# Kernel tuning notes

Measured on AMD Instinct MI355X. Metric: run time of the kernel, lower is better.

## Reference

```python
"""Two-layer hybrid decoder trunk.

Each layer has three pre-RMSNorm residual sub-layers:
  1. parallel head-group token mixer (Hymba-style): one combined input projection whose
     columns are partitioned among three mixers, all reading the same normalised input:
       A) stick-breaking attention (8 heads x 64, strictly causal, no positional encoding)
       B) chunked spatial-gating MLP (gMLP SGU, 4 channel groups x 64, causal 128x128 per chunk)
       C) gated linear attention (GLA, 4 heads, dk=32, dv=64, low-rank data-dependent gate)
     the three group outputs are concatenated (512+256+256 = 1024) into one output projection.
  2. cross-attention (4 heads) into 256 fixed memory tokens.
  3. PEER product-key expert retrieval FFN (16384 single-neuron experts, 8 heads, top-16).
A final RMSNorm is applied to the residual stream.

Inputs : x (BATCH, SEQ, D_MODEL) float32, mem (BATCH, 256, D_MODEL) float32, per-layer
         parameters stacked on a leading DEPTH axis.
Output : (BATCH, SEQ, D_MODEL)
"""
import jax, jax.numpy as jnp
from jax import lax
import numpy as np

D_MODEL = 1024
BATCH = 16
SEQ = 2048
DEPTH = 2

N_MEM = 256
EPS = 1e-6

SB_HEADS = 8
SB_HEAD_DIM = 64
SB_WIDTH = SB_HEADS * SB_HEAD_DIM
SB_BLOCK = 128
SG_GROUPS = 4
SG_GROUP_DIM = 64
SG_WIDTH = SG_GROUPS * SG_GROUP_DIM
SG_CHUNK = 128
GLA_HEADS = 4
GLA_DK = 32
GLA_DV = 64
GLA_KEY_WIDTH = GLA_HEADS * GLA_DK
GLA_WIDTH = GLA_HEADS * GLA_DV
GLA_GATE_RANK = 16
GLA_TAU = 16.0
GLA_CHUNK = 128

MIX_WIDTH = SB_WIDTH + SG_WIDTH + GLA_WIDTH
IN_SPLITS = [SB_WIDTH, SB_WIDTH, SB_WIDTH,
             SG_WIDTH, SG_WIDTH,
             GLA_KEY_WIDTH, GLA_KEY_WIDTH,
             GLA_WIDTH, GLA_WIDTH,
             GLA_GATE_RANK]
IN_WIDTH = sum(IN_SPLITS)

X_HEADS = 4
X_HEAD_DIM = D_MODEL // X_HEADS

PEER_HEADS = 8
PEER_KEYS = 128
PEER_N = PEER_KEYS * PEER_KEYS
PEER_DQ = 128
PEER_TOPK = 16
PEER_TOKENS = 128


def rmsnorm(x, gain):
    xf = x.astype(jnp.float32)
    y = xf * lax.rsqrt(jnp.mean(xf * xf, axis=-1, keepdims=True) + EPS)
    return (y * gain.astype(jnp.float32)).astype(x.dtype)


def stick_breaking_attention(q, k, v):
    S = q.shape[2]
    scale = SB_HEAD_DIM ** -0.5
    outs = []
    for start in range(0, S, SB_BLOCK):
        end = start + SB_BLOCK
        kb, vb = k[:, :, :end], v[:, :, :end]
        z = jnp.einsum('bhtd,bhsd->bhts', q[:, :, start:end], kb).astype(jnp.float32) * scale
        t_pos = start + jnp.arange(SB_BLOCK)[:, None]
        s_pos = jnp.arange(end)[None, :]
        mask = s_pos < t_pos
        log_not = jnp.where(mask, jax.nn.log_sigmoid(-z), 0.0)
        later = lax.cumsum(log_not, axis=3, reverse=True) - log_not
        w = jnp.where(mask, jnp.exp(jax.nn.log_sigmoid(z) + later), 0.0)
        outs.append(jnp.einsum('bhts,bhsd->bhtd', w.astype(vb.dtype), vb))
    return jnp.concatenate(outs, axis=2)


def spatial_gating(u, v, v_gain, w_s, b_s):
    B, S, _ = u.shape
    u = jax.nn.gelu(u)
    v = rmsnorm(jax.nn.gelu(v), v_gain)
    v = v.reshape(B, S // SG_CHUNK, SG_CHUNK, SG_GROUPS, SG_GROUP_DIM)
    causal = jnp.tril(jnp.ones((SG_CHUNK, SG_CHUNK), dtype=bool))
    w = jnp.where(causal, w_s, jnp.zeros_like(w_s))
    mixed = jnp.einsum('gts,bcsgd->bctgd', w, v) + b_s.T[:, :, None]
    return u * mixed.reshape(B, S, SG_WIDTH)


def gated_linear_attention(q, k, v, log_a):
    B, H, S, dk = q.shape
    dv = v.shape[-1]
    n = S // GLA_CHUNK

    def chunks(t):
        t = t.astype(jnp.float32).reshape(B, H, n, GLA_CHUNK, t.shape[-1])
        return jnp.moveaxis(t, 2, 0)

    qc = chunks(q) * dk ** -0.5
    kc, vc, gc = chunks(k), chunks(v), chunks(log_a)
    causal = jnp.tril(jnp.ones((GLA_CHUNK, GLA_CHUNK), dtype=bool))[:, :, None]

    def step(state, inp):
        qi, ki, vi, gi = inp
        b = jnp.cumsum(gi, axis=2)
        o_inter = jnp.einsum('bhtk,bhkv->bhtv', qi * jnp.exp(b), state)
        diff = b[:, :, :, None, :] - b[:, :, None, :, :]
        decay = jnp.exp(jnp.where(causal, diff, -jnp.inf))
        scores = jnp.einsum('bhtk,bhsk,bhtsk->bhts', qi, ki, decay)
        o_intra = jnp.einsum('bhts,bhsv->bhtv', scores, vi)
        b_end = b[:, :, -1:, :]
        state = (jnp.exp(b_end[:, :, 0, :, None]) * state
                 + jnp.einsum('bhsk,bhsv->bhkv', ki * jnp.exp(b_end - b), vi))
        return state, o_inter + o_intra

    state0 = jnp.zeros((B, H, dk, dv), jnp.float32)
    _, o = lax.scan(step, state0, (qc, kc, vc, gc))
    o = jnp.moveaxis(o, 0, 2).reshape(B, H, S, dv)
    return o.astype(v.dtype)


def hybrid_mixer(h, w_in, sg_v_gain, sg_w_spatial, sg_b_spatial,
                 gla_w_gate, gla_b_gate, gla_out_gain, w_out):
    B, S, _ = h.shape
    proj = h @ w_in
    offsets = np.cumsum(IN_SPLITS)[:-1].tolist()
    sb_q, sb_k, sb_v, sg_u, sg_v, g_q, g_k, g_v, g_o, g_a = jnp.split(proj, offsets, axis=-1)

    def heads(t, n_heads):
        return t.reshape(B, S, n_heads, -1).transpose(0, 2, 1, 3)

    y_sb = stick_breaking_attention(heads(sb_q, SB_HEADS), heads(sb_k, SB_HEADS), heads(sb_v, SB_HEADS))
    y_sb = y_sb.transpose(0, 2, 1, 3).reshape(B, S, SB_WIDTH)

    y_sg = spatial_gating(sg_u, sg_v, sg_v_gain, sg_w_spatial, sg_b_spatial)

    log_a = jax.nn.log_sigmoid((g_a @ gla_w_gate + gla_b_gate).astype(jnp.float32)) / GLA_TAU
    y_gla = gated_linear_attention(heads(g_q, GLA_HEADS), heads(g_k, GLA_HEADS),
                                   heads(g_v, GLA_HEADS), heads(log_a, GLA_HEADS))
    y_gla = y_gla.transpose(0, 2, 1, 3)
    y_gla = rmsnorm(y_gla, gla_out_gain.reshape(GLA_HEADS, GLA_DV)).reshape(B, S, GLA_WIDTH)
    y_gla = y_gla * jax.nn.silu(g_o)

    return jnp.concatenate([y_sb, y_sg, y_gla], axis=-1) @ w_out


def memory_cross_attention(h, mem, mem_gain, w_q, w_kv, w_o):
    B, S, D = h.shape
    m = rmsnorm(mem, mem_gain)
    q = (h @ w_q).reshape(B, S, X_HEADS, X_HEAD_DIM)
    k, v = jnp.split(m @ w_kv, 2, axis=-1)
    k = k.reshape(B, -1, X_HEADS, X_HEAD_DIM)
    v = v.reshape(B, -1, X_HEADS, X_HEAD_DIM)
    s = jnp.einsum('bthd,bmhd->bhtm', q, k).astype(jnp.float32) * X_HEAD_DIM ** -0.5
    p = jax.nn.softmax(s, axis=-1).astype(v.dtype)
    o = jnp.einsum('bhtm,bmhd->bthd', p, v).reshape(B, S, D)
    return o @ w_o


def peer_ffn(h, w_q, sub_keys, expert_u, expert_v):
    B, S, D = h.shape
    tokens = h.reshape(-1, PEER_TOKENS, D)

    def block(xt):
        T = xt.shape[0]
        q = (xt @ w_q).reshape(T, PEER_HEADS, 2, PEER_DQ // 2)
        scores = jnp.einsum('thpd,hpnd->thpn', q, sub_keys).astype(jnp.float32)
        s_top, i_top = lax.top_k(scores, PEER_TOPK)
        cand = s_top[:, :, 0, :, None] + s_top[:, :, 1, None, :]
        cand_idx = i_top[:, :, 0, :, None] * PEER_KEYS + i_top[:, :, 1, None, :]
        c_s, c_i = lax.top_k(cand.reshape(T, PEER_HEADS, -1), PEER_TOPK)
        idx = jnp.take_along_axis(cand_idx.reshape(T, PEER_HEADS, -1), c_i, axis=-1)
        g = jax.nn.softmax(c_s, axis=-1).astype(xt.dtype)
        act = jax.nn.gelu(jnp.einsum('td,thkd->thk', xt, expert_u[idx]))
        return jnp.einsum('thk,thkd->td', g * act, expert_v[idx])

    return lax.map(block, tokens).reshape(B, S, D)


def setup_inputs(seed: int = 0) -> dict:
    key = jax.random.key(seed)
    ks = jax.random.split(key, 22)
    L, D = DEPTH, D_MODEL

    def nrm(k, shape, scale):
        return jax.random.normal(k, shape, jnp.float32) * scale

    def gain(k, shape):
        return 1.0 + 0.05 * jax.random.normal(k, shape, jnp.float32)

    return {
        'x': nrm(ks[0], (BATCH, SEQ, D), 1.0),
        'mem': nrm(ks[1], (BATCH, N_MEM, D), 1.0),
        'norm_mix': gain(ks[2], (L, D)),
        'w_in': nrm(ks[3], (L, D, IN_WIDTH), D ** -0.5),
        'sg_v_gain': gain(ks[4], (L, SG_WIDTH)),
        'sg_w_spatial': nrm(ks[5], (L, SG_GROUPS, SG_CHUNK, SG_CHUNK), SG_CHUNK ** -0.5),
        'sg_b_spatial': gain(ks[6], (L, SG_GROUPS, SG_CHUNK)),
        'gla_w_gate': nrm(ks[7], (L, GLA_GATE_RANK, GLA_KEY_WIDTH), GLA_GATE_RANK ** -0.5),
        'gla_b_gate': gain(ks[8], (L, GLA_KEY_WIDTH)),
        'gla_out_gain': gain(ks[9], (L, GLA_WIDTH)),
        'w_out': nrm(ks[10], (L, MIX_WIDTH, D), MIX_WIDTH ** -0.5),
        'norm_mem': gain(ks[11], (L, D)),
        'mem_gain': gain(ks[12], (L, D)),
        'w_cq': nrm(ks[13], (L, D, D), D ** -0.5),
        'w_ckv': nrm(ks[14], (L, D, 2 * D), D ** -0.5),
        'w_co': nrm(ks[15], (L, D, D), D ** -0.5),
        'norm_ffn': gain(ks[16], (L, D)),
        'peer_w_q': nrm(ks[17], (L, D, PEER_HEADS * PEER_DQ), D ** -0.5),
        'peer_sub_keys': nrm(ks[18], (L, PEER_HEADS, 2, PEER_KEYS, PEER_DQ // 2), (PEER_DQ // 2) ** -0.5),
        'peer_u': nrm(ks[19], (L, PEER_N, D), D ** -0.5),
        'peer_v': nrm(ks[20], (L, PEER_N, D), (PEER_HEADS * PEER_TOPK) ** -0.5),
        'final_gain': gain(ks[21], (D,)),
    }


def reference(x, mem, norm_mix, w_in, sg_v_gain, sg_w_spatial, sg_b_spatial,
              gla_w_gate, gla_b_gate, gla_out_gain, w_out, norm_mem, mem_gain,
              w_cq, w_ckv, w_co, norm_ffn, peer_w_q, peer_sub_keys, peer_u, peer_v,
              final_gain):
    for l in range(DEPTH):
        h = rmsnorm(x, norm_mix[l])
        x = x + hybrid_mixer(h, w_in[l], sg_v_gain[l], sg_w_spatial[l], sg_b_spatial[l],
                             gla_w_gate[l], gla_b_gate[l], gla_out_gain[l], w_out[l])
        h = rmsnorm(x, norm_mem[l])
        x = x + memory_cross_attention(h, mem, mem_gain[l], w_cq[l], w_ckv[l], w_co[l])
        h = rmsnorm(x, norm_ffn[l])
        x = x + peer_ffn(h, peer_w_q[l], peer_sub_keys[l], peer_u[l], peer_v[l])
    return rmsnorm(x, final_gain)
```

## Files before the change

### kernel.hip

```cpp
#include <hip/hip_runtime.h>
#include <hip/hip_cooperative_groups.h>
#include <cstdio>
#include <cstdint>
#include <cmath>
namespace cg = cooperative_groups;

#ifndef PHMASK
#define PHMASK 0xFFFF
#endif
#define EN(n) (((PHMASK) >> (n)) & 1)
#ifndef PROBE_REP_K
#define PROBE_REP_K (-2)
#endif
#ifndef MK_ONE_LAUNCH
#define MK_ONE_LAUNCH 1
#endif

#define LAS __attribute__((address_space(3)))
typedef unsigned short bf16_t;
typedef short bf16x8 __attribute__((ext_vector_type(8)));
typedef short s16x4 __attribute__((ext_vector_type(4)));
typedef short v4i16_t __attribute__((ext_vector_type(4)));
typedef float f32x4 __attribute__((ext_vector_type(4)));
typedef float f32x2 __attribute__((ext_vector_type(2)));
typedef float f32x16 __attribute__((ext_vector_type(16)));
typedef unsigned u32x4 __attribute__((ext_vector_type(4)));
typedef unsigned u32x2 __attribute__((ext_vector_type(2)));
typedef __bf16 bf16x2_t __attribute__((ext_vector_type(2)));
#define DI __device__ __forceinline__
#define MFMA32(a, b, c) __builtin_amdgcn_mfma_f32_32x32x16_bf16((a), (b), (c), 0, 0, 0)

constexpr int BATCH = 16, SEQ = 2048, DM = 1024, MTOK = BATCH * SEQ, DEPTH = 2;
constexpr int NMEM = 256, MMEM = BATCH * NMEM;
constexpr int INW = 2832, LDP = 2944, NPROJ = 3072;
constexpr int C_SBQ = 0, C_SBK = 512, C_SBV = 1024, C_SGU = 1536, C_SGV = 1792, C_GQ = 2048, C_GK = 2176, C_GV = 2304, C_GO = 2560, C_GA = 2816;
constexpr float EPS = 1e-6f;
constexpr float LOG2E = 1.4426950408889634f;

constexpr size_t MiB = 1u << 20;
constexpr size_t WS_CTL = 0;
constexpr size_t WS_SUBK = 1 * MiB;
constexpr size_t WS_WSP = WS_SUBK + 512 * 1024;
constexpr size_t WS_RSTDM = WS_WSP + 256 * 1024;
constexpr size_t WS_SS = 2 * MiB;
constexpr size_t WS_W = 8 * MiB;
constexpr size_t W_IN = 0, W_OUT = 6 * MiB, W_CQ = 8 * MiB, W_CKV = 10 * MiB, W_CO = 14 * MiB, W_PQ = 16 * MiB, W_LAYER = 18 * MiB;
constexpr size_t WS_MEMB = 44 * MiB;
constexpr size_t WS_KMEM = 52 * MiB;
constexpr size_t WS_TAB = 84 * MiB;
constexpr size_t WS_XB = 148 * MiB;
constexpr size_t WS_YCAT = 212 * MiB;
constexpr size_t WS_PROJ = 276 * MiB;
constexpr size_t WS_GKV = 460 * MiB;
constexpr size_t WS_GD = 468 * MiB;
constexpr size_t WS_END = 469 * MiB;

DI unsigned cvtpk(float lo, float hi) { f32x2 v = {lo, hi}; bf16x2_t b = __builtin_convertvector(v, bf16x2_t); return __builtin_bit_cast(unsigned, b); }
DI bf16_t cvt1(float v) { return (bf16_t)(cvtpk(v, 0.f) & 0xffffu); }
DI float bf2f(unsigned short b) { return __uint_as_float((unsigned)b << 16); }
DI float bflo(unsigned w) { return __uint_as_float(w << 16); }
DI float bfhi(unsigned w) { return __uint_as_float(w & 0xffff0000u); }
DI int crow(int r, int hi) { return (r & 3) + 8 * (r >> 2) + 4 * hi; }
DI float fexp2(float x) { return __builtin_amdgcn_exp2f(x); }
DI float flog2(float x) { return __builtin_amdgcn_logf(x); }
DI float frcp(float x) { return __builtin_amdgcn_rcpf(x); }
DI float gelu_tanh(float x) { const float y2 = x * (1.5957691216057308f + 0.0713548162726009f * x * x); return x * frcp(1.f + fexp2(-y2 * LOG2E)); }
DI float silu(float x) { return x * frcp(1.f + fexp2(-x * LOG2E)); }
DI float wave_sum(float v) {
#pragma unroll
    for (int o = 1; o < 64; o <<= 1) v += __shfl_xor(v, o);
    return v;
}
DI s16x4 vtr(LAS const char* p) { return __builtin_bit_cast(s16x4, __builtin_amdgcn_ds_read_tr16_b64_v4i16((LAS v4i16_t*)p)); }
DI bf16x8 cat8(s16x4 lo, s16x4 hi) { return __builtin_shufflevector(lo, hi, 0, 1, 2, 3, 4, 5, 6, 7); }
DI bf16x8 pack8(float a0, float a1, float a2, float a3, float a4, float a5, float a6, float a7) {
    u32x4 p; p[0] = cvtpk(a0, a1); p[1] = cvtpk(a2, a3); p[2] = cvtpk(a4, a5); p[3] = cvtpk(a6, a7); return __builtin_bit_cast(bf16x8, p);
}
#define LDS_WAIT() asm volatile("s_waitcnt lgkmcnt(0)" ::: "memory")
#define LDS_SYNC() do { asm volatile("s_waitcnt lgkmcnt(0)" ::: "memory"); __builtin_amdgcn_s_barrier(); asm volatile("" ::: "memory"); } while (0)
#define WG_SYNC() do { asm volatile("s_waitcnt vmcnt(0) lgkmcnt(0)" ::: "memory"); __builtin_amdgcn_s_barrier(); asm volatile("" ::: "memory"); } while (0)

namespace pg8 {
constexpr int BM = 256, BK = 64, HALF = 128, HTB = HALF * BK * 2, STAGE_BYTES = 8 * HTB, NXCD = 8, WGM = 8;
__host__ __device__ __forceinline__ int lds_byte(int r, int c) { const int st = (r >> 4) * 2 + (c >> 5), rr = r & 15, cc = c & 31, ob = rr * 64 + cc * 2; return st * 1024 + (ob ^ (((ob >> 9) & 1) << 5)); }
__host__ __device__ __forceinline__ void stage_rc(int b, int& R, int& C) { const int st = b / 1024, sb = b % 1024, swz = sb ^ (((sb >> 9) & 1) << 5); R = (st >> 1) * 16 + swz / 64; C = (st & 1) * 32 + (swz % 64) / 2; }
__host__ __device__ __forceinline__ int perm32(int rho) { const int n = rho >> 4, i = rho & 15; return 8 * (i >> 2) + 4 * n + (i & 3); }

struct Unit { int pm, pn; size_t aoff, boff; };
struct Gemm { const bf16_t* A; const bf16_t* Bt; int lda, ldb, K; };

struct StaticOrder {
    int nM, nN, nwg, G, c, lda, ldb;
    __device__ void init(int M, int N, int G_, int c_, int lda_, int ldb_) { nM = M / BM; nN = N / BM; nwg = nM * nN; G = G_; c = c_; lda = lda_; ldb = ldb_; }
    __device__ bool next(int i, Unit& u) const {
        const long L = (long)i * G + c; if (L >= nwg) return false;
        int wgid = (int)L; { const int q = nwg / NXCD, r = nwg % NXCD, xcd = wgid % NXCD, off = wgid / NXCD; wgid = (xcd < r ? xcd * (q + 1) : r * (q + 1) + (xcd - r) * q) + off; }
        const int nig = WGM * nN, gid = wgid / nig, fm = gid * WGM, gsz = (nM - fm) < WGM ? (nM - fm) : WGM;
        u.pm = fm + ((wgid % nig) % gsz); u.pn = (wgid % nig) / gsz;
        u.aoff = (size_t)u.pm * BM * lda; u.boff = (size_t)u.pn * BM * ldb; return true;
    }
};
struct XOrder {
    int G, c, mode;
    __device__ bool next(int i, Unit& u) const {
        const int L = i * G + c; if (L >= 512) return false;
        u.pm = L >> 2; u.pn = L & 3; const int b = u.pm >> 3;
        u.aoff = (size_t)u.pm * 256 * 1024 + u.pn * 256;
        u.boff = mode == 0 ? (size_t)b * 256 * 1024 + u.pn * 256 : (size_t)(b * 4 + u.pn) * 256 * 256;
        return true;
    }
};

struct XOrder2 {
    StaticOrder S; int mode;
    __device__ bool next(int i, Unit& u) const {
        if (!S.next(i, u)) return false; const int b = u.pm >> 3;
        u.aoff = (size_t)u.pm * 256 * 1024 + u.pn * 256;
        u.boff = mode == 0 ? (size_t)b * 256 * 1024 + u.pn * 256 : (size_t)(b * 4 + u.pn) * 256 * 256;
        return true;
    }
};

DI float row_rstd_from_ss(const float* ss, int row, int fq) {
    const f32x4 v = *(const f32x4*)(ss + (size_t)row * 16 + 4 * fq);
    float s = (v[0] + v[1]) + (v[2] + v[3]); s += __shfl_xor(s, 16); s += __shfl_xor(s, 32);
    return 1.0f / sqrtf(s * (1.0f / 1024.0f) + EPS);
}
struct EpiBf16 {
    static constexpr bool PERM = true;
    bf16_t* O; int ldc; const float* ss; float cscale; int ncols;
    DI void operator()(f32x4 (&acc)[2][2][4][2], const Unit& u, int wr, int wc, int fr, int fq) const {
        const int row0 = u.pm * BM + wr * 64 + fr, col0 = u.pn * BM + wc * 32 + 8 * fq;
#pragma unroll
        for (int ai = 0; ai < 2; ++ai)
#pragma unroll
            for (int m = 0; m < 4; ++m) {
                const int row = row0 + ai * HALF + m * 16;
                float rs = cscale; if (ss) rs *= row_rstd_from_ss(ss, row, fq);
                bf16_t* rowp = O + (size_t)row * ldc + col0;
#pragma unroll
                for (int bj = 0; bj < 2; ++bj) if (col0 + bj * HALF < ncols) {
                    const f32x4 v0 = acc[ai][bj][m][0] * rs, v1 = acc[ai][bj][m][1] * rs;
                    u32x4 w; w.x = cvtpk(v0[0], v0[1]); w.y = cvtpk(v0[2], v0[3]); w.z = cvtpk(v1[0], v1[1]); w.w = cvtpk(v1[2], v1[3]);
                    *(u32x4*)(rowp + bj * HALF) = w; }
            }
    }
};
struct EpiKV {
    static constexpr bool PERM = true;
    bf16_t* Kd; bf16_t* VT; const float* rvec;
    DI void operator()(f32x4 (&acc)[2][2][4][2], const Unit& u, int wr, int wc, int fr, int fq) const {
        const int row0 = u.pm * BM + wr * 64 + fr;
#pragma unroll
        for (int ai = 0; ai < 2; ++ai)
#pragma unroll
            for (int m = 0; m < 4; ++m) {
                const int row = row0 + ai * HALF + m * 16; const float rs = rvec[row];
#pragma unroll
                for (int bj = 0; bj < 2; ++bj) {
                    const f32x4 v0 = acc[ai][bj][m][0] * rs, v1 = acc[ai][bj][m][1] * rs;
                    const unsigned w0 = cvtpk(v0[0], v0[1]), w1 = cvtpk(v0[2], v0[3]), w2 = cvtpk(v1[0], v1[1]), w3 = cvtpk(v1[2], v1[3]);
                    if (u.pn < 4) {
                        u32x4 w; w.x = w0; w.y = w1; w.z = w2; w.w = w3;
                        *(u32x4*)(Kd + (size_t)row * 1024 + u.pn * BM + bj * HALF + wc * 32 + 8 * fq) = w;
                    } else {
                        const int key = row & 255, dv0 = bj * HALF + wc * 32 + 8 * fq;
                        bf16_t* p = VT + ((size_t)(u.pm * 4 + (u.pn - 4)) * 256 + dv0) * 256 + key;
                        p[0 * 256] = (bf16_t)w0; p[1 * 256] = (bf16_t)(w0 >> 16); p[2 * 256] = (bf16_t)w1; p[3 * 256] = (bf16_t)(w1 >> 16);
                        p[4 * 256] = (bf16_t)w2; p[5 * 256] = (bf16_t)(w2 >> 16); p[6 * 256] = (bf16_t)w3; p[7 * 256] = (bf16_t)(w3 >> 16);
                    }
                }
            }
    }
};
struct EpiResid {
    static constexpr bool PERM = true;
    bf16_t* XB; float* ss;
    DI void operator()(f32x4 (&acc)[2][2][4][2], const Unit& u, int wr, int wc, int fr, int fq) const {
        const int row0 = u.pm * BM + wr * 64 + fr, col0 = u.pn * BM + wc * 32 + 8 * fq;
#pragma unroll
        for (int ai = 0; ai < 2; ++ai)
#pragma unroll
            for (int m = 0; m < 4; ++m) {
                const int row = row0 + ai * HALF + m * 16; float s = 0.f;
#pragma unroll
                for (int bj = 0; bj < 2; ++bj) {
                    const size_t off = (size_t)row * 1024 + col0 + bj * HALF;
                    const u32x4 o = *(const u32x4*)(XB + off); const f32x4 a0 = acc[ai][bj][m][0], a1 = acc[ai][bj][m][1];
                    u32x4 w; w.x = cvtpk(bflo(o.x) + a0[0], bfhi(o.x) + a0[1]); w.y = cvtpk(bflo(o.y) + a0[2], bfhi(o.y) + a0[3]);
                    w.z = cvtpk(bflo(o.z) + a1[0], bfhi(o.z) + a1[1]); w.w = cvtpk(bflo(o.w) + a1[2], bfhi(o.w) + a1[3]);
                    *(u32x4*)(XB + off) = w;
#pragma unroll
                    for (int q = 0; q < 4; ++q) { const float x0 = bflo(w[q]), x1 = bfhi(w[q]); s += x0 * x0 + x1 * x1; }
                }
                s += __shfl_xor(s, 16); s += __shfl_xor(s, 32);
                if (fq == 0) ss[(size_t)row * 16 + u.pn * 4 + wc] = s;
            }
    }
};
struct EpiSoftmax {
    static constexpr bool PERM = true;
    bf16_t* P; LAS float* xm; LAS float* xs;
    DI void operator()(f32x4 (&acc)[2][2][4][2], const Unit& u, int wr, int wc, int fr, int fq) const {
#pragma unroll
        for (int ai = 0; ai < 2; ++ai)
#pragma unroll
            for (int m = 0; m < 4; ++m) {
                float v = -INFINITY;
#pragma unroll
                for (int bj = 0; bj < 2; ++bj)
#pragma unroll
                    for (int n = 0; n < 2; ++n) { const f32x4 x = acc[ai][bj][m][n]; v = fmaxf(v, fmaxf(fmaxf(x[0], x[1]), fmaxf(x[2], x[3]))); }
                v = fmaxf(v, __shfl_xor(v, 16)); v = fmaxf(v, __shfl_xor(v, 32));
                if (fq == 0) xm[(ai * HALF + wr * 64 + m * 16 + fr) * 4 + wc] = v;
            }
        LDS_WAIT(); __builtin_amdgcn_s_barrier(); asm volatile("" ::: "memory");
#pragma unroll
        for (int ai = 0; ai < 2; ++ai)
#pragma unroll
            for (int m = 0; m < 4; ++m) {
                const f32x4 q = *(LAS const f32x4*)(xm + (ai * HALF + wr * 64 + m * 16 + fr) * 4);
                const float g = fmaxf(fmaxf(q[0], q[1]), fmaxf(q[2], q[3])); float s = 0.f;
#pragma unroll
                for (int bj = 0; bj < 2; ++bj)
#pragma unroll
                    for (int n = 0; n < 2; ++n) { f32x4 x = acc[ai][bj][m][n]; x[0] = fexp2(x[0] - g); x[1] = fexp2(x[1] - g); x[2] = fexp2(x[2] - g); x[3] = fexp2(x[3] - g); acc[ai][bj][m][n] = x; s += (x[0] + x[1]) + (x[2] + x[3]); }
                s += __shfl_xor(s, 16); s += __shfl_xor(s, 32);
                if (fq == 0) xs[(ai * HALF + wr * 64 + m * 16 + fr) * 4 + wc] = s;
            }
        LDS_WAIT(); __builtin_amdgcn_s_barrier(); asm volatile("" ::: "memory");
        const int row0 = u.pm * BM + wr * 64 + fr, col0 = u.pn * BM + wc * 32 + 8 * fq;
#pragma unroll
        for (int ai = 0; ai < 2; ++ai)
#pragma unroll
            for (int m = 0; m < 4; ++m) {
                const f32x4 q = *(LAS const f32x4*)(xs + (ai * HALF + wr * 64 + m * 16 + fr) * 4);
                const float inv = 1.0f / ((q[0] + q[1]) + (q[2] + q[3]));
                bf16_t* rowp = P + (size_t)(row0 + ai * HALF + m * 16) * 1024 + col0;
#pragma unroll
                for (int bj = 0; bj < 2; ++bj) {
                    const f32x4 v0 = acc[ai][bj][m][0] * inv, v1 = acc[ai][bj][m][1] * inv;
                    u32x4 w; w.x = cvtpk(v0[0], v0[1]); w.y = cvtpk(v0[2], v0[3]); w.z = cvtpk(v1[0], v1[1]); w.w = cvtpk(v1[2], v1[3]);
                    *(u32x4*)(rowp + bj * HALF) = w; }
            }
    }
};

template <class Epi, class Sched, bool ALIGN_EPI>
__device__ __forceinline__ void gemm_phase(LAS unsigned char* lds, const Gemm g, const Sched& S, const Epi& E) {
    int tid = threadIdx.x; asm volatile("" : "+v"(tid));
    const int wid = __builtin_amdgcn_readfirstlane(tid >> 6), lane = tid & 63, wr = wid >> 2, wc = wid & 3, fr = lane & 15, fq = lane >> 4;
    const int K = g.K, nt = K / BK;
    unsigned voffA[2], voffB[2];
#pragma unroll
    for (int i = 0; i < 2; ++i) { int R, C; stage_rc(tid * 16 + i * 8192, R, C); const int Rb = Epi::PERM ? ((R & ~31) + perm32(R & 31)) : R;
        voffA[i] = (unsigned)(R * g.lda + C) * 2u; voffB[i] = (unsigned)(Rb * g.ldb + C) * 2u; }
    const size_t kstep = (size_t)(BK * 2);
    const size_t hstepA = (size_t)HALF * g.lda * 2, hstepB = (size_t)HALF * g.ldb * 2;
    const unsigned ldsw = (unsigned)wid * 1024u;
    const int aoff = lds_byte(wr * 64 + fr, fq * 8), boff = lds_byte(wc * 32 + fr, fq * 8);
#define PG8_SA(b, h) (((b) * 2 + (h)) * HTB)
#define PG8_SB(b, h) ((4 + (b) * 2 + (h)) * HTB)
#define PG8_STAGE(bufoff, gbase, voff) do { _Pragma("unroll") for (int _i = 0; _i < 2; ++_i) \
        __builtin_amdgcn_global_load_lds((const unsigned*)((const char*)(gbase) + (voff)[_i]), (LAS unsigned*)(lds + (bufoff) + ldsw + _i * 8192), 16, 0, 0); } while (0)
#define PG8_LDA(dst, b, h) do { _Pragma("unroll") for (int m = 0; m < 4; ++m) _Pragma("unroll") for (int k = 0; k < 2; ++k) dst[m][k] = *(const LAS bf16x8*)(lds + PG8_SA(b, h) + aoff + m * 2048 + k * 1024); } while (0)
#define PG8_LDB(dst, b, h) do { _Pragma("unroll") for (int n = 0; n < 2; ++n) _Pragma("unroll") for (int k = 0; k < 2; ++k) dst[n][k] = *(const LAS bf16x8*)(lds + PG8_SB(b, h) + boff + n * 2048 + k * 1024); } while (0)
#define PG8_MMA(ai, bj, At, Bt) do { __builtin_amdgcn_s_setprio(1); _Pragma("unroll") for (int m = 0; m < 4; ++m) _Pragma("unroll") for (int n = 0; n < 2; ++n) _Pragma("unroll") for (int k = 0; k < 2; ++k) \
        acc[ai][bj][m][n] = __builtin_amdgcn_mfma_f32_16x16x32_bf16(Bt[n][k], At[m][k], acc[ai][bj][m][n], 0, 0, 0); __builtin_amdgcn_s_setprio(0); } while (0)
#define PG8_WAIT_V(n) asm volatile("s_waitcnt vmcnt(" #n ")" ::: "memory")
#define PG8_WAIT_L(n) asm volatile("s_waitcnt lgkmcnt(" #n ")" ::: "memory")
#define PG8_BAR __builtin_amdgcn_s_barrier()
#define PG8_SCHED __builtin_amdgcn_sched_barrier(0)
    Unit cur, nxt; int ui = 0;
    if (!S.next(0, cur)) return;
    f32x4 acc[2][2][4][2];
#pragma unroll
    for (int a = 0; a < 2; ++a)
#pragma unroll
        for (int b = 0; b < 2; ++b)
#pragma unroll
            for (int m = 0; m < 4; ++m)
#pragma unroll
                for (int n = 0; n < 2; ++n) acc[a][b][m][n] = (f32x4){0.f, 0.f, 0.f, 0.f};
    bf16x8 At[4][2], B0[2][2], B1[2][2];
    const char* cA = (const char*)g.A + cur.aoff * 2; const char* cB = (const char*)g.Bt + cur.boff * 2;
    PG8_STAGE(PG8_SB(0, 0), cB, voffB); PG8_STAGE(PG8_SB(0, 1), cB + hstepB, voffB); PG8_STAGE(PG8_SA(0, 0), cA, voffA); PG8_STAGE(PG8_SA(0, 1), cA + hstepA, voffA);
    if (wr == 1) PG8_BAR;
    PG8_WAIT_V(2); PG8_BAR;
    PG8_STAGE(PG8_SB(1, 0), cB + kstep, voffB); PG8_STAGE(PG8_SA(1, 0), cA + kstep, voffA); PG8_STAGE(PG8_SB(1, 1), cB + hstepB + kstep, voffB);
    PG8_WAIT_V(6); PG8_BAR;
    for (;;) {
        const bool has_next = S.next(ui + 1, nxt);
        const char* nA = has_next ? (const char*)g.A + nxt.aoff * 2 : cA; const char* nB = has_next ? (const char*)g.Bt + nxt.boff * 2 : cB;
#pragma unroll 1
        for (int t = 0; t < nt; t += 2) {
            const bool last = (t == nt - 2);
            const char* a1 = cA + (size_t)(t + 1) * kstep;
            const char* a2 = last ? nA : cA + (size_t)(t + 2) * kstep; const char* b2 = last ? nB : cB + (size_t)(t + 2) * kstep;
            const char* a3 = a2 + kstep; const char* b3 = b2 + kstep;
            PG8_LDB(B0, 0, 0); PG8_LDB(B1, 0, 1); PG8_SCHED; PG8_LDA(At, 0, 0); PG8_STAGE(PG8_SA(1, 1), a1 + hstepA, voffA);
            PG8_WAIT_V(8); PG8_WAIT_L(0); PG8_BAR; PG8_MMA(0, 0, At, B0); PG8_MMA(0, 1, At, B1); PG8_BAR; PG8_SCHED;
            PG8_LDA(At, 0, 1); PG8_STAGE(PG8_SB(0, 0), b2, voffB); PG8_STAGE(PG8_SB(0, 1), b2 + hstepB, voffB); PG8_STAGE(PG8_SA(0, 0), a2, voffA);
            PG8_WAIT_V(8); PG8_WAIT_L(0); PG8_BAR; PG8_MMA(1, 0, At, B0); PG8_MMA(1, 1, At, B1); PG8_BAR; PG8_SCHED;
            PG8_LDB(B0, 1, 0); PG8_LDB(B1, 1, 1); PG8_SCHED; PG8_LDA(At, 1, 0); PG8_STAGE(PG8_SA(0, 1), a2 + hstepA, voffA);
            PG8_WAIT_V(8); PG8_WAIT_L(0); PG8_BAR; PG8_MMA(0, 0, At, B0); PG8_MMA(0, 1, At, B1); PG8_BAR; PG8_SCHED;
            PG8_LDA(At, 1, 1); PG8_STAGE(PG8_SB(1, 0), b3, voffB); PG8_STAGE(PG8_SB(1, 1), b3 + hstepB, voffB); PG8_STAGE(PG8_SA(1, 0), a3, voffA);
            PG8_WAIT_V(8); PG8_WAIT_L(0); PG8_BAR; PG8_MMA(1, 0, At, B0); PG8_MMA(1, 1, At, B1); PG8_BAR; PG8_SCHED;
        }
        if constexpr (ALIGN_EPI) { if (wr == 0) PG8_BAR; }
        E(acc, cur, wr, wc, fr, fq);
        if (!has_next) break;
#pragma unroll
        for (int a = 0; a < 2; ++a)
#pragma unroll
            for (int b = 0; b < 2; ++b)
#pragma unroll
                for (int m = 0; m < 4; ++m)
#pragma unroll
                    for (int n = 0; n < 2; ++n) acc[a][b][m][n] = (f32x4){0.f, 0.f, 0.f, 0.f};
        cur = nxt; cA = nA; cB = nB; ++ui;
        if constexpr (ALIGN_EPI) { if (wr == 1) PG8_BAR; }
    }
    PG8_WAIT_V(0);
    if constexpr (!ALIGN_EPI) { if (wr == 0) PG8_BAR; }
    PG8_BAR;
#undef PG8_SA
#undef PG8_SB
#undef PG8_STAGE
#undef PG8_LDA
#undef PG8_LDB
#undef PG8_MMA
#undef PG8_WAIT_V
#undef PG8_WAIT_L
#undef PG8_BAR
#undef PG8_SCHED
}
}

constexpr int NWAVES = 8, NTHR = 512, GRID = 256;
constexpr int RING_BYTES = 131072, XCH_OFF = RING_BYTES, LDS_BYTES = 147456;
struct Args { const float* in[22]; float* out; unsigned char* ws; int ph_lo, ph_hi; };
enum { I_X = 0, I_MEM, I_NORM_MIX, I_W_IN, I_SG_VG, I_SG_W, I_SG_B, I_GLA_WG, I_GLA_BG, I_GLA_OG, I_W_OUT, I_NORM_MEM, I_MEM_GAIN, I_W_CQ, I_W_CKV, I_W_CO, I_NORM_FFN, I_PEER_WQ, I_PEER_SK, I_PEER_U, I_PEER_V, I_FINAL_G };

struct Frame {
    LAS unsigned char* lds; int tid, lane, wave, bx, gw; static constexpr int G = GRID, NGW = GRID * NWAVES;
    float* X; unsigned char* ws;
};
#define INP(i) (args.in[(i)])

#define XB_TMO      128
#define XB_XCNT(j)  (256  + 64 * (j))
#define XB_XSUB(j)  (1280 + 64 * (j))
#define XB_XGEN(j)  (2304 + 64 * (j))
#define XB_TOP      3328
#define XB_TOPGEN   3392
#define XCD_BAR_WORDS 3456
#define XB_SPIN_CAP (1u << 22)
DI unsigned xb_ld(unsigned* p)              { return __hip_atomic_load(p, __ATOMIC_RELAXED, __HIP_MEMORY_SCOPE_AGENT); }
DI unsigned xb_add(unsigned* p, unsigned v) { return __hip_atomic_fetch_add(p, v, __ATOMIC_RELAXED, __HIP_MEMORY_SCOPE_AGENT); }
DI unsigned xb_xcc_id() { return (unsigned)__builtin_amdgcn_s_getreg((3 << 11) | 20) & 0xFu; }
#define XB_SPIN(cond, bar) do { unsigned _sp = 0; while (cond) { __builtin_amdgcn_s_sleep(1); \
    if ((++_sp & 255u) == 0u) { if (xb_ld(&(bar)[XB_TMO])) break; if (_sp > XB_SPIN_CAP) { atomicAdd(&(bar)[XB_TMO], 1u); break; } } } } while (0)
struct XcdBarrier { unsigned* bar; unsigned x; volatile LAS unsigned* st; };
DI XcdBarrier xcd_barrier_post(unsigned* bar, volatile LAS unsigned* st) {
    XcdBarrier b; b.bar = bar; b.x = xb_xcc_id(); b.st = st;
    if (threadIdx.x == 0) (void)xb_add(&bar[XB_XCNT(b.x)], 1u);
    return b;
}
DI void xcd_barrier_complete(unsigned* bar, unsigned x, unsigned& nloc, unsigned& nx) {
    const unsigned G = gridDim.x * gridDim.y * gridDim.z;
    unsigned sum, cnt, mine, sp = 0u;
    for (;;) {
        sum = 0u; cnt = 0u; mine = 0u;
#pragma unroll
        for (unsigned j = 0; j < 16; ++j) { const unsigned c = xb_ld(&bar[XB_XCNT(j)]); sum += c; cnt += (c > 0u) ? 1u : 0u; mine = (j == x) ? c : mine; }
        if (sum == G) break;
        __builtin_amdgcn_s_sleep(1);
        if ((++sp & 255u) == 0u) { if (xb_ld(&bar[XB_TMO])) break; if (sp > XB_SPIN_CAP) { atomicAdd(&bar[XB_TMO], 1u); break; } }
    }
    nloc = mine > 0u ? mine : 1u; nx = cnt > 0u ? cnt : 1u;
}
DI void xcd_barrier(const XcdBarrier& b) {
    asm volatile("s_waitcnt vmcnt(0)" ::: "memory");
    __syncthreads();
    if (threadIdx.x == 0) {
        unsigned* bar = b.bar;
        __builtin_amdgcn_s_waitcnt(0);
        unsigned nloc = b.st[0], nx = b.st[1];
        if (nloc == 0u) { xcd_barrier_complete(bar, b.x, nloc, nx); b.st[0] = nloc; b.st[1] = nx; }
        const unsigned old = xb_add(&bar[XB_XSUB(b.x)], 1u);
        const unsigned gen = old / nloc;
        if (old + 1u == (gen + 1u) * nloc) {
            __builtin_amdgcn_fence(__ATOMIC_RELEASE, "agent");
            asm volatile("s_waitcnt vmcnt(0)" ::: "memory");
            const unsigned og = xb_add(&bar[XB_TOP], 1u);
            const unsigned tg = og / nx;
            if (og + 1u == (tg + 1u) * nx) xb_add(&bar[XB_TOPGEN], 1u);
            else XB_SPIN(xb_ld(&bar[XB_TOPGEN]) == tg, bar);
            __builtin_amdgcn_fence(__ATOMIC_ACQUIRE, "agent");
            xb_add(&bar[XB_XGEN(b.x)], 1u);
            asm volatile("s_waitcnt vmcnt(0)" ::: "memory");
        } else {
            XB_SPIN(xb_ld(&bar[XB_XGEN(b.x)]) == gen, bar);
            __builtin_amdgcn_fence(__ATOMIC_ACQUIRE, "agent");
            asm volatile("s_waitcnt vmcnt(0)" ::: "memory");
        }
    }
    __syncthreads();
}

DI void p0_transpose_item(const float* W, int ldw, int N, int K, const float* gain, bf16_t* WT, LAS float* scr, int item, int lane) {
    const int nblk = N / 32, kb = item / nblk, nb = item % nblk, k0 = 64 * kb, n0 = 32 * nb;
#pragma unroll 8
    for (int i = 0; i < 32; ++i) { const int kk = 2 * i + (lane >> 5); float w = W[(size_t)(k0 + kk) * ldw + n0 + (lane & 31)]; if (gain) w *= gain[k0 + kk]; scr[kk * 33 + (lane & 31)] = w; }
    LDS_WAIT(); asm volatile("" ::: "memory");
    const int c = lane & 7;
#pragma unroll
    for (int j = 0; j < 4; ++j) { const int n = (lane >> 3) + 8 * j; const LAS float* s = scr + (8 * c) * 33 + n;
        u32x4 o; o.x = cvtpk(s[0 * 33], s[1 * 33]); o.y = cvtpk(s[2 * 33], s[3 * 33]); o.z = cvtpk(s[4 * 33], s[5 * 33]); o.w = cvtpk(s[6 * 33], s[7 * 33]);
        *(u32x4*)(WT + (size_t)(n0 + n) * K + k0 + 8 * c) = o; }
    LDS_WAIT(); asm volatile("" ::: "memory");
}
DI unsigned fp4x8(const f32x4 a, const f32x4 b, float inv) {
    unsigned w = 0;
    w = __builtin_amdgcn_cvt_scalef32_pk_fp4_f32(w, a[0] * inv, a[1] * inv, 1.0f, 0); w = __builtin_amdgcn_cvt_scalef32_pk_fp4_f32(w, a[2] * inv, a[3] * inv, 1.0f, 1);
    w = __builtin_amdgcn_cvt_scalef32_pk_fp4_f32(w, b[0] * inv, b[1] * inv, 1.0f, 2); w = __builtin_amdgcn_cvt_scalef32_pk_fp4_f32(w, b[2] * inv, b[3] * inv, 1.0f, 3);
    return w;
}
DI float wave_max(float v) {
#pragma unroll
    for (int o = 1; o < 64; o <<= 1) v = fmaxf(v, __shfl_xor(v, o));
    return v;
}
DI void convert_tables(const Frame& F, const Args& args, int l, int wv, int nwv) {
    const float* gn = INP(I_NORM_FFN) + l * 1024 + 16 * F.lane;
    f32x4 g[4];
#pragma unroll
    for (int q = 0; q < 4; ++q) g[q] = *(const f32x4*)(gn + 4 * q);
    for (int r0 = wv; r0 < 2 * 16384; r0 += 4 * nwv) {
        f32x4 v[4][4];
#pragma unroll
        for (int j = 0; j < 4; ++j) { const int r = min(r0 + j * nwv, 2 * 16384 - 1), isv = r >= 16384, e = r & 16383;
            const float* src = (isv ? INP(I_PEER_V) : INP(I_PEER_U)) + ((size_t)l * 16384 + e) * 1024 + 16 * F.lane;
#pragma unroll
            for (int q = 0; q < 4; ++q) v[j][q] = *(const f32x4*)(src + 4 * q); }
#pragma unroll
        for (int j = 0; j < 4; ++j) { const int r = r0 + j * nwv, isv = r >= 16384, e = r & 16383; float am = 0.f;
            if (r < 2 * 16384) {
#pragma unroll
            for (int q = 0; q < 4; ++q) { if (!isv) v[j][q] = v[j][q] * g[q];
                am = fmaxf(am, fmaxf(fmaxf(fabsf(v[j][q][0]), fabsf(v[j][q][1])), fmaxf(fabsf(v[j][q][2]), fabsf(v[j][q][3])))); }
            am = wave_max(am);
            const float sc = bf2f(cvt1(am > 0.f ? am * (1.0f / 6.0f) : 1.0f)), inv = 1.0f / sc;
            u32x2 w; w.x = fp4x8(v[j][0], v[j][1], inv); w.y = fp4x8(v[j][2], v[j][3], inv);
            *(u32x2*)(F.ws + WS_TAB + (size_t)l * 16 * MiB + (size_t)isv * 8 * MiB + (size_t)e * 512 + 8 * F.lane) = w;
            if (F.lane == 0) ((bf16_t*)(F.ws + WS_TAB + 32 * MiB))[((size_t)l * 16384 + e) * 2 + isv] = cvt1(sc); } }
    }
}
struct TDesc { const float* W; const float* gain; bf16_t* WT; int ldw, nblk; };
DI TDesc tdesc(const Frame& F, const Args& args, int l, int t) {
    TDesc D; D.gain = nullptr; D.ldw = 1024; D.nblk = 32; size_t woff;
    switch (t) {
    case 0: D.W = INP(I_W_IN) + (size_t)l * 1024 * INW; D.ldw = INW; D.nblk = 88; D.gain = INP(I_NORM_MIX) + l * 1024; woff = W_IN; break;
    case 1: D.W = INP(I_W_OUT) + (size_t)l * 1024 * 1024; woff = W_OUT; break;
    case 2: D.W = INP(I_W_CQ) + (size_t)l * 1024 * 1024; D.gain = INP(I_NORM_MEM) + l * 1024; woff = W_CQ; break;
    case 3: D.W = INP(I_W_CKV) + (size_t)l * 1024 * 2048; D.ldw = 2048; D.nblk = 64; D.gain = INP(I_MEM_GAIN) + l * 1024; woff = W_CKV; break;
    case 4: D.W = INP(I_W_CO) + (size_t)l * 1024 * 1024; woff = W_CO; break;
    default: D.W = INP(I_PEER_WQ) + (size_t)l * 1024 * 1024; D.gain = INP(I_NORM_FFN) + l * 1024; woff = W_PQ; break;
    }
    D.WT = (bf16_t*)(F.ws + WS_W + l * W_LAYER + woff); return D;
}
DI void titem_load(const TDesc& D, int item, int lane, float (&v)[32]) {
    const int kb = item / D.nblk, nb = item % D.nblk, k0 = 64 * kb, n0 = 32 * nb;
#pragma unroll
    for (int i = 0; i < 32; ++i) { const int kk = 2 * i + (lane >> 5); float w = D.W[(size_t)(k0 + kk) * D.ldw + n0 + (lane & 31)]; if (D.gain) w *= D.gain[k0 + kk]; v[i] = w; }
}
DI void titem_store(const TDesc& D, int item, int lane, LAS float* scr, const float (&v)[32]) {
    const int kb = item / D.nblk, nb = item % D.nblk, k0 = 64 * kb, n0 = 32 * nb;
#pragma unroll
    for (int i = 0; i < 32; ++i) scr[(2 * i + (lane >> 5)) * 33 + (lane & 31)] = v[i];
    LDS_WAIT(); asm volatile("" ::: "memory");
    const int c = lane & 7;
#pragma unroll
    for (int j = 0; j < 4; ++j) { const int n = (lane >> 3) + 8 * j; const LAS float* s = scr + (8 * c) * 33 + n;
        u32x4 o; o.x = cvtpk(s[0 * 33], s[1 * 33]); o.y = cvtpk(s[2 * 33], s[3 * 33]); o.z = cvtpk(s[4 * 33], s[5 * 33]); o.w = cvtpk(s[6 * 33], s[7 * 33]);
        *(u32x4*)(D.WT + (size_t)(n0 + n) * 1024 + k0 + 8 * c) = o; }
    LDS_WAIT(); asm volatile("" ::: "memory");
}
DI int tl_index(int part, int e) {
    if (part == 0) return e < 1408 ? e : e < 2432 ? 2432 + (e - 1408) : 4480 + 2432 + (e - 2432);
    return e < 1024 ? 1408 + e : e < 2048 ? 3456 + (e - 1024) : e < 4480 ? 4480 + (e - 2048) : 4480 + 3456 + (e - 4480);
}
DI void transpose_list(const Frame& F, const Args& args, LAS float* scr, int wv, int nwv, int part) {
    constexpr int NIT_L = 16 * 88 + 4 * 16 * 32 + 16 * 64;
    const int NIT = part == 0 ? 3456 : 5504;
    float va[32], vb[32]; TDesc Da{}, Db{}; int la = 0, lb = 0;
#define TI_DECODE(e_, D_, loc_) do { const int it_ = tl_index(part, (e_)); const int l_ = it_ / NIT_L; int r_ = it_ % NIT_L; int t_; \
        if (r_ < 1408) t_ = 0; else if (r_ < 1920) { t_ = 1; r_ -= 1408; } else if (r_ < 2432) { t_ = 2; r_ -= 1920; } else if (r_ < 3456) { t_ = 3; r_ -= 2432; } else if (r_ < 3968) { t_ = 4; r_ -= 3456; } else { t_ = 5; r_ -= 3968; } \
        D_ = tdesc(F, args, l_, t_); loc_ = r_; } while (0)
    int it = wv;
    if (it < NIT) { TI_DECODE(it, Da, la); titem_load(Da, la, F.lane, va); }
    for (;;) {
        int itn = it + nwv;
        if (itn < NIT) { TI_DECODE(itn, Db, lb); titem_load(Db, lb, F.lane, vb); }
        if (it < NIT) titem_store(Da, la, F.lane, scr, va);
        it = itn; if (it >= NIT) break;
        itn = it + nwv;
        if (itn < NIT) { TI_DECODE(itn, Da, la); titem_load(Da, la, F.lane, va); }
        titem_store(Db, lb, F.lane, scr, vb);
        it = itn; if (it >= NIT) break;
    }
#undef TI_DECODE
}
DI void p0_prologue(const Frame& F, const Args& args) {
    LAS float* scr = (LAS float*)(F.lds + F.wave * 16384);
    transpose_list(F, args, scr, F.gw, F.NGW, 0);
    const int gt = F.bx * NTHR + F.tid, nthr = F.G * NTHR;
    for (int i = gt; i < DEPTH * 256 * 1024; i += nthr) {
        const int l = i / (256 * 1024), r = i % (256 * 1024), j = r >> 10, k = r & 1023;
        bf16_t* Wi = (bf16_t*)(F.ws + WS_W + l * W_LAYER) + W_IN / 2;
        float v = 0.f;
        if (j < 128) {
            const float* wi = INP(I_W_IN) + (size_t)l * 1024 * INW + (size_t)k * INW + 2816; const float* wg = INP(I_GLA_WG) + l * 16 * 128 + j;
#pragma unroll
            for (int q4 = 0; q4 < 4; ++q4) { const f32x4 w4 = *(const f32x4*)(wi + 4 * q4);
#pragma unroll
                for (int e = 0; e < 4; ++e) v += w4[e] * wg[(4 * q4 + e) * 128]; }
            v *= INP(I_NORM_MIX)[l * 1024 + k];
        }
        Wi[(size_t)(2816 + j) * 1024 + k] = cvt1(v);
    }
    { bf16_t* WSP = (bf16_t*)(F.ws + WS_WSP); const float* sw = INP(I_SG_W);
      for (int i = gt; i < DEPTH * 4 * 128 * 128; i += nthr) { const int s = i & 127, t = (i >> 7) & 127; WSP[i] = cvt1(s <= t ? sw[i] : 0.f); }
      bf16_t* SK = (bf16_t*)(F.ws + WS_SUBK); const float* sk = INP(I_PEER_SK);
      for (int i = gt; i < DEPTH * 8 * 2 * 128 * 64; i += nthr) SK[i] = cvt1(sk[i]); }
    { float* SS = (float*)(F.ws + WS_SS); bf16_t* XB = (bf16_t*)(F.ws + WS_XB); const float* x = INP(I_X);
      for (int m0 = F.gw; m0 < MTOK; m0 += 4 * F.NGW) {
          f32x4 v[4][4];
#pragma unroll
          for (int i = 0; i < 4; ++i) { const f32x4* xr = (const f32x4*)(x + (size_t)(m0 + i * F.NGW) * 1024) + F.lane;
#pragma unroll
              for (int j = 0; j < 4; ++j) v[i][j] = xr[64 * j]; }
#pragma unroll
          for (int i = 0; i < 4; ++i) { const int m = m0 + i * F.NGW; float s = 0.f; u32x2 w[4];
#pragma unroll
              for (int j = 0; j < 4; ++j) { w[j].x = cvtpk(v[i][j][0], v[i][j][1]); w[j].y = cvtpk(v[i][j][2], v[i][j][3]);
                  s += (bflo(w[j].x) * bflo(w[j].x) + bfhi(w[j].x) * bfhi(w[j].x)) + (bflo(w[j].y) * bflo(w[j].y) + bfhi(w[j].y) * bfhi(w[j].y)); }
              s = wave_sum(s);
              u32x2* xb = (u32x2*)(XB + (size_t)m * 1024) + F.lane;
#pragma unroll
              for (int j = 0; j < 4; ++j) xb[64 * j] = w[j];
              if (F.lane < 16) SS[(size_t)m * 16 + F.lane] = F.lane == 0 ? s : 0.f; }
      }
      bf16_t* MB = (bf16_t*)(F.ws + WS_MEMB); float* RM = (float*)(F.ws + WS_RSTDM); const float* mem = INP(I_MEM);
      for (int m = F.gw; m < MMEM; m += F.NGW) {
          const f32x4* xr = (const f32x4*)(mem + (size_t)m * 1024) + F.lane; f32x4 v[4]; float s = 0.f;
#pragma unroll
          for (int j = 0; j < 4; ++j) { v[j] = xr[64 * j]; s += (v[j][0] * v[j][0] + v[j][1] * v[j][1]) + (v[j][2] * v[j][2] + v[j][3] * v[j][3]); }
          s = wave_sum(s);
          u32x2* xb = (u32x2*)(MB + (size_t)m * 1024) + F.lane;
#pragma unroll
          for (int j = 0; j < 4; ++j) { u32x2 w; w.x = cvtpk(v[j][0], v[j][1]); w.y = cvtpk(v[j][2], v[j][3]); xb[64 * j] = w; }
          if (F.lane == 0) RM[m] = 1.0f / sqrtf(s * (1.0f / 1024.0f) + EPS);
      } }
}

constexpr int SBV_PITCH = 192;
DI void sb_unit2(const bf16_t* PROJ, bf16_t* YCAT, int b, int h, int qp, LAS char* vl, int lane) {
    const int q = lane & 31, hh = lane >> 5;
    const size_t rowbase = (size_t)b * SEQ; const int qa = 2 * qp, qb = qa + 1;
    bf16x8 qfA[4], qfB[4];
    { const bf16_t* qrow = PROJ + (rowbase + qa * 32 + q) * LDP + C_SBQ + h * 64 + hh * 8;
#pragma unroll
      for (int s = 0; s < 4; ++s) { qfA[s] = *(const bf16x8*)(qrow + 16 * s); qfB[s] = *(const bf16x8*)(qrow + 32 * LDP + 16 * s); } }
    f32x16 oA0, oA1, oB0, oB1;
#pragma unroll
    for (int r = 0; r < 16; ++r) { oA0[r] = 0.f; oA1[r] = 0.f; oB0[r] = 0.f; oB1[r] = 0.f; }
    float RA = 1.f, RB = 1.f;
    const float zs = 0.125f * LOG2E;
    const int i16 = lane & 15, tq = i16 >> 2, tp = i16 & 3, blk = (lane >> 4) & 1;
    bf16x8 kf[4]; u32x4 vr[4];
#define SB_LOAD_TILE(kt_, kf, vr) do { const bf16_t* krow_ = PROJ + (rowbase + (kt_) * 32 + q) * LDP + C_SBK + h * 64 + hh * 8; \
        _Pragma("unroll") for (int s_ = 0; s_ < 4; ++s_) kf[s_] = *(const bf16x8*)(krow_ + 16 * s_); \
        _Pragma("unroll") for (int i_ = 0; i_ < 4; ++i_) { const int c_ = lane + 64 * i_, row_ = c_ >> 3, ch_ = c_ & 7; vr[i_] = *(const u32x4*)(PROJ + (rowbase + (kt_) * 32 + row_) * LDP + C_SBV + h * 64 + ch_ * 8); } } while (0)
#define SB_MATH(Z, DIAG, R, O0, O1) { \
        float L[16];                                        \
        _Pragma("unroll") for (int r = 0; r < 16; ++r) { \
            const float e = fexp2(fminf(Z[r] * zs, 100.f)), nb = __builtin_amdgcn_rcpf(1.f + e), be = e * nb; \
            const bool valid = !(DIAG) || (crow(r, hh) < q); \
            L[r] = valid ? nb : 1.f; Z[r] = valid ? be : 0.f; } \
        float G[4], Go[4]; \
        _Pragma("unroll") for (int g = 0; g < 4; ++g) { G[g] = (L[4 * g] * L[4 * g + 1]) * (L[4 * g + 2] * L[4 * g + 3]); Go[g] = __shfl_xor(G[g], 32); } \
        float base[4]; float run = 1.f; \
        _Pragma("unroll") for (int g = 3; g >= 0; --g) { base[g] = run * (hh == 0 ? Go[g] : 1.f); run *= G[g] * Go[g]; } \
        float P[16]; \
        _Pragma("unroll") for (int g = 0; g < 4; ++g) { \
            const float c3 = R * base[g], c2 = c3 * L[4 * g + 3], c1 = c2 * L[4 * g + 2], c0 = c1 * L[4 * g + 1]; \
            P[4 * g + 3] = Z[4 * g + 3] * c3; P[4 * g + 2] = Z[4 * g + 2] * c2; P[4 * g + 1] = Z[4 * g + 1] * c1; P[4 * g + 0] = Z[4 * g + 0] * c0; } \
        R *= run; \
        const bf16x8 p0 = pack8(P[0], P[1], P[2], P[3], P[4], P[5], P[6], P[7]), p1 = pack8(P[8], P[9], P[10], P[11], P[12], P[13], P[14], P[15]); \
        _Pragma("unroll") for (int s = 0; s < 2; ++s) { \
            const LAS char* vb = vl + (16 * s + 4 * hh + tq) * SBV_PITCH + blk * 32 + tp * 8; \
            const bf16x8 a0 = cat8(vtr(vb), vtr(vb + 8 * SBV_PITCH)), a1 = cat8(vtr(vb + 64), vtr(vb + 8 * SBV_PITCH + 64)); \
            O0 = MFMA32(a0, s == 0 ? p0 : p1, O0); O1 = MFMA32(a1, s == 0 ? p0 : p1, O1); } }
#define SB_ZERO(Z) _Pragma("unroll") for (int r = 0; r < 16; ++r) Z[r] = 0.f;
#define SB_VTOLDS(VR) _Pragma("unroll") for (int i = 0; i < 4; ++i) { const int c = lane + 64 * i, row = c >> 3, ch = c & 7; *(LAS u32x4*)(vl + row * SBV_PITCH + ch * 16) = VR[i]; }
    SB_LOAD_TILE(qb, kf, vr);
    {
        f32x16 zB; SB_ZERO(zB)
#pragma unroll
        for (int s = 0; s < 4; ++s) zB = MFMA32(kf[s], qfB[s], zB);
        SB_VTOLDS(vr)
        SB_LOAD_TILE(qa, kf, vr);
        SB_MATH(zB, true, RB, oB0, oB1)
    }
#define SB_STEP2(kt) { \
        f32x16 zA, zB; SB_ZERO(zA) SB_ZERO(zB) \
        _Pragma("unroll") for (int s = 0; s < 4; ++s) { zA = MFMA32(kf[s], qfA[s], zA); zB = MFMA32(kf[s], qfB[s], zB); } \
        SB_VTOLDS(vr) \
        if (kt > 0) SB_LOAD_TILE(kt - 1, kf, vr); \
        SB_MATH(zA, (kt == qa), RA, oA0, oA1) \
        SB_MATH(zB, false, RB, oB0, oB1) \
        if (__all(RA < 4.2e-18f && RB < 4.2e-18f)) break;        \
    }
    for (int kt = qa; kt >= 0; --kt) SB_STEP2(kt)
#undef SB_STEP2
#undef SB_VTOLDS
#undef SB_ZERO
#undef SB_MATH
#undef SB_LOAD_TILE
    bf16_t* orow = YCAT + (rowbase + qa * 32 + q) * 1024 + h * 64 + 4 * hh;
#pragma unroll
    for (int g = 0; g < 4; ++g) {
        u32x2 w0; w0.x = cvtpk(oA0[4 * g], oA0[4 * g + 1]); w0.y = cvtpk(oA0[4 * g + 2], oA0[4 * g + 3]); *(u32x2*)(orow + 8 * g) = w0;
        u32x2 w1; w1.x = cvtpk(oA1[4 * g], oA1[4 * g + 1]); w1.y = cvtpk(oA1[4 * g + 2], oA1[4 * g + 3]); *(u32x2*)(orow + 32 + 8 * g) = w1;
        u32x2 w2; w2.x = cvtpk(oB0[4 * g], oB0[4 * g + 1]); w2.y = cvtpk(oB0[4 * g + 2], oB0[4 * g + 3]); *(u32x2*)(orow + 32 * 1024 + 8 * g) = w2;
        u32x2 w3; w3.x = cvtpk(oB1[4 * g], oB1[4 * g + 1]); w3.y = cvtpk(oB1[4 * g + 2], oB1[4 * g + 3]); *(u32x2*)(orow + 32 * 1024 + 32 + 8 * g) = w3;
    }
}

constexpr int SGV_PITCH = 576;
DI void sgu_unit(const Frame& F, const Args& args, int l, int b, int c, const bf16_t* PROJ, bf16_t* YCAT) {
    const size_t m0 = (size_t)b * SEQ + c * 128;
    LAS char* Vn = (LAS char*)F.lds;
    {
      const int t = F.tid >> 2, part = F.tid & 3; const bf16_t* vrow = PROJ + (m0 + t) * LDP + C_SGV + part * 64; const float* gn = INP(I_SG_VG) + l * 256 + part * 64;
      float gv[64]; float s = 0.f;
#pragma unroll
      for (int i = 0; i < 8; ++i) { const u32x4 w = *(const u32x4*)(vrow + 8 * i);
#pragma unroll
          for (int j = 0; j < 4; ++j) { const float a = gelu_tanh(bflo(w[j])), bb = gelu_tanh(bfhi(w[j])); gv[8 * i + 2 * j] = a; gv[8 * i + 2 * j + 1] = bb; s += a * a + bb * bb; } }
      s += __shfl_xor(s, 1); s += __shfl_xor(s, 2);
      const float rstd = 1.0f / sqrtf(s * (1.0f / 256.0f) + EPS);
#pragma unroll
      for (int i = 0; i < 8; ++i) { const f32x4 g0 = *(const f32x4*)(gn + 8 * i), g1 = *(const f32x4*)(gn + 8 * i + 4);
          u32x4 w; w.x = cvtpk(gv[8 * i] * rstd * g0[0], gv[8 * i + 1] * rstd * g0[1]); w.y = cvtpk(gv[8 * i + 2] * rstd * g0[2], gv[8 * i + 3] * rstd * g0[3]);
          w.z = cvtpk(gv[8 * i + 4] * rstd * g1[0], gv[8 * i + 5] * rstd * g1[1]); w.w = cvtpk(gv[8 * i + 6] * rstd * g1[2], gv[8 * i + 7] * rstd * g1[3]);
          *(LAS u32x4*)(Vn + t * SGV_PITCH + (part * 64 + 8 * i) * 2) = w; } }
    WG_SYNC();
    {
      const int g = F.wave >> 1, db = F.wave & 1, lane = F.lane, r32 = lane & 31, hh = lane >> 5;
      const int i16 = lane & 15, tq = i16 >> 2, tp = i16 & 3, blk = (lane >> 4) & 1;
      const bf16_t* Wg = (const bf16_t*)(F.ws + WS_WSP) + ((size_t)(l * 4 + g) * 128) * 128;
      const float* bias = INP(I_SG_B) + (l * 4 + g) * 128;
      const int ch0 = g * 64 + db * 32 + 4 * hh;
#pragma unroll 1
      for (int tb = 0; tb < 4; ++tb) {
          const int t = tb * 32 + r32;
          u32x2 uw[4];
#pragma unroll
          for (int gi = 0; gi < 4; ++gi) uw[gi] = *(const u32x2*)(PROJ + (m0 + t) * LDP + C_SGU + ch0 + 8 * gi);
          const float bt = bias[t];
          bf16x8 wfa[4][2];
#pragma unroll
          for (int sb = 0; sb < 4; ++sb) if (sb <= tb) {
#pragma unroll
              for (int ks = 0; ks < 2; ++ks) wfa[sb][ks] = *(const bf16x8*)(Wg + (size_t)t * 128 + sb * 32 + 16 * ks + 8 * hh);
          }
          f32x16 acc;
#pragma unroll
          for (int r = 0; r < 16; ++r) acc[r] = 0.f;
#pragma unroll
          for (int sb = 0; sb < 4; ++sb) if (sb <= tb) {
#pragma unroll
              for (int ks = 0; ks < 2; ++ks) {
                  const LAS char* vb = Vn + (sb * 32 + 16 * ks + 8 * hh + tq) * SGV_PITCH + (g * 64 + db * 32 + blk * 16) * 2 + tp * 8;
                  const bf16x8 vf = cat8(vtr(vb), vtr(vb + 4 * SGV_PITCH));
                  acc = MFMA32(vf, wfa[sb][ks], acc);
              }
          }
          bf16_t* yo = YCAT + (m0 + t) * 1024 + 512 + ch0;
#pragma unroll
          for (int gi = 0; gi < 4; ++gi) {
              const float y0 = gelu_tanh(bflo(uw[gi].x)) * (acc[4 * gi] + bt), y1 = gelu_tanh(bfhi(uw[gi].x)) * (acc[4 * gi + 1] + bt);
              const float y2 = gelu_tanh(bflo(uw[gi].y)) * (acc[4 * gi + 2] + bt), y3 = gelu_tanh(bfhi(uw[gi].y)) * (acc[4 * gi + 3] + bt);
              u32x2 wv; wv.x = cvtpk(y0, y1); wv.y = cvtpk(y2, y3); *(u32x2*)(yo + 8 * gi) = wv;
          }
      } }
    WG_SYNC();
}

constexpr int GQ_PITCH = 80, GV_PITCH = 192, GS_PITCH = 80;
constexpr int GL_QT = 0, GL_KT = GL_QT + 128 * GQ_PITCH, GL_VV = GL_KT + 128 * GQ_PITCH, GL_ST = GL_VV + 128 * GV_PITCH, GL_SEG = GL_ST + 64 * GS_PITCH,
              GL_D = GL_SEG + 16 * 32 * 4, GL_SSQ = GL_D + 32 * 4, GL_END = GL_SSQ + 128 * 2 * 4;
DI void gla_chain(const Frame& F, const Args& args, int l, int b, int h, const bf16_t* PROJ, bf16_t* YCAT) {
    LAS char* L = (LAS char*)F.lds;
    LAS float* SEG = (LAS float*)(L + GL_SEG); LAS float* Dd = (LAS float*)(L + GL_D); LAS float* SSQ = (LAS float*)(L + GL_SSQ);
    const int tid = F.tid, lane = F.lane, w = F.wave, r32 = lane & 31, hh = lane >> 5;
    const int i16 = lane & 15, tq = i16 >> 2, tp = i16 & 3, blk = (lane >> 4) & 1;
    for (int i = tid; i < 64 * GS_PITCH / 4; i += NTHR) ((LAS unsigned*)(L + GL_ST))[i] = 0u;
    f32x16 st;
#pragma unroll
    for (int r = 0; r < 16; ++r) st[r] = 0.f;
    const int j = tid & 31, seg = tid >> 5;
    const float bg = INP(I_GLA_BG)[l * 128 + h * 32 + j];
    const int tb = w & 3, dh = w >> 2;
    float ga[8], kr[8], qr[8]; u32x4 vv[2];
#define GC_LOAD(c_) do { const size_t m0_ = (size_t)b * SEQ + (c_) * 128; \
        _Pragma("unroll") for (int i_ = 0; i_ < 8; ++i_) { const bf16_t* p_ = PROJ + (m0_ + seg * 8 + i_) * LDP + h * 32 + j; ga[i_] = bf2f(p_[C_GA]); kr[i_] = bf2f(p_[C_GK]); qr[i_] = bf2f(p_[C_GQ]); } \
        _Pragma("unroll") for (int i_ = 0; i_ < 2; ++i_) { const int cc_ = tid + 512 * i_, row_ = cc_ >> 3, ch_ = cc_ & 7; vv[i_] = *(const u32x4*)(PROJ + (m0_ + row_) * LDP + C_GV + h * 64 + ch_ * 8); } } while (0)
    GC_LOAD(0);
    LDS_SYNC();
#pragma unroll 1
    for (int c = 0; c < 16; ++c) {
        const size_t m0 = (size_t)b * SEQ + c * 128;
        float bc[8]; float run = 0.f;
#pragma unroll
        for (int i = 0; i < 8; ++i) {
            const float g = ga[i] + bg;
            const float sp = fmaxf(-g, 0.f) + flog2(1.f + fexp2(-fabsf(g) * LOG2E)) * 0.6931471805599453f;
            run += -sp * (1.0f / 16.0f); bc[i] = run;
        }
        SEG[seg * 32 + j] = run;
#pragma unroll
        for (int i = 0; i < 2; ++i) { const int cc = tid + 512 * i, row = cc >> 3, ch = cc & 7; *(LAS u32x4*)(L + GL_VV + row * GV_PITCH + ch * 16) = vv[i]; }
        LDS_SYNC();
        float pre = 0.f;
#pragma unroll
        for (int s2 = 0; s2 < 15; ++s2) { const float v_ = SEG[s2 * 32 + j]; pre += s2 < seg ? v_ : 0.f; }
#pragma unroll
        for (int i = 0; i < 8; ++i) {
            const int t = seg * 8 + i; const float bb = pre + bc[i];
            *(LAS bf16_t*)(L + GL_QT + t * GQ_PITCH + j * 2) = cvt1(qr[i] * 0.17677669529663687f * fexp2(bb * LOG2E));
            *(LAS bf16_t*)(L + GL_KT + t * GQ_PITCH + j * 2) = cvt1(kr[i] * fexp2(-bb * LOG2E));
            if (t == 127) Dd[j] = fexp2(bb * LOG2E);
        }
        if (c < 15) GC_LOAD(c + 1);
        u32x2 gov[4];
        { const bf16_t* go = PROJ + (m0 + tb * 32 + r32) * LDP + C_GO + h * 64 + dh * 32 + 4 * hh;
#pragma unroll
          for (int g = 0; g < 4; ++g) gov[g] = *(const u32x2*)(go + 8 * g); }
        LDS_SYNC();
        f32x16 o;
#pragma unroll
        for (int r = 0; r < 16; ++r) o[r] = 0.f;
        bf16x8 qf[2];
#pragma unroll
        for (int ks = 0; ks < 2; ++ks) qf[ks] = *(LAS const bf16x8*)(L + GL_QT + (tb * 32 + r32) * GQ_PITCH + (16 * ks + 8 * hh) * 2);
        for (int sb = 0; sb <= tb; ++sb) {
            f32x16 sT;
#pragma unroll
            for (int r = 0; r < 16; ++r) sT[r] = 0.f;
#pragma unroll
            for (int ks = 0; ks < 2; ++ks) { const bf16x8 kf = *(LAS const bf16x8*)(L + GL_KT + (sb * 32 + r32) * GQ_PITCH + (16 * ks + 8 * hh) * 2); sT = MFMA32(kf, qf[ks], sT); }
            if (sb == tb) {
#pragma unroll
                for (int r = 0; r < 16; ++r) if (crow(r, hh) > r32) sT[r] = 0.f;
            }
            const bf16x8 p0 = pack8(sT[0], sT[1], sT[2], sT[3], sT[4], sT[5], sT[6], sT[7]), p1 = pack8(sT[8], sT[9], sT[10], sT[11], sT[12], sT[13], sT[14], sT[15]);
#pragma unroll
            for (int s = 0; s < 2; ++s) {
                const LAS char* vb = L + GL_VV + (sb * 32 + 16 * s + 4 * hh + tq) * GV_PITCH + (dh * 32 + blk * 16) * 2 + tp * 8;
                const bf16x8 a = cat8(vtr(vb), vtr(vb + 8 * GV_PITCH));
                o = MFMA32(a, s == 0 ? p0 : p1, o);
            }
        }
#pragma unroll
        for (int ks = 0; ks < 2; ++ks) {
            const bf16x8 a = *(LAS const bf16x8*)(L + GL_ST + (dh * 32 + r32) * GS_PITCH + (16 * ks + 8 * hh) * 2);
            o = MFMA32(a, qf[ks], o);
        }
        if (tb == 0) {
#pragma unroll
            for (int ks = 0; ks < 8; ++ks) {
                const LAS char* kb = L + GL_KT + (16 * ks + 8 * hh + tq) * GQ_PITCH + (blk * 16) * 2 + tp * 8;
                const bf16x8 a = cat8(vtr(kb), vtr(kb + 4 * GQ_PITCH));
                const LAS char* vb = L + GL_VV + (16 * ks + 8 * hh + tq) * GV_PITCH + (dh * 32 + blk * 16) * 2 + tp * 8;
                const bf16x8 bfr = cat8(vtr(vb), vtr(vb + 4 * GV_PITCH));
                st = MFMA32(a, bfr, st);
            }
#pragma unroll
            for (int r = 0; r < 16; ++r) st[r] *= Dd[crow(r, hh)];
        }
        float ssq = 0.f;
#pragma unroll
        for (int r = 0; r < 16; ++r) ssq += o[r] * o[r];
        ssq += __shfl_xor(ssq, 32);
        if (hh == 0) SSQ[(tb * 32 + r32) * 2 + dh] = ssq;
        LDS_SYNC();
        {
            const int t = tb * 32 + r32; const float tot = SSQ[t * 2] + SSQ[t * 2 + 1]; const float rstd = 1.0f / sqrtf(tot * (1.0f / 64.0f) + EPS);
            const float* gn = INP(I_GLA_OG) + l * 256 + h * 64 + dh * 32 + 4 * hh;
            bf16_t* yo = YCAT + (m0 + t) * 1024 + 768 + h * 64 + dh * 32 + 4 * hh;
#pragma unroll
            for (int g = 0; g < 4; ++g) {
                const u32x2 gw = gov[g]; const f32x4 gg = *(const f32x4*)(gn + 8 * g);
                const float y0 = o[4 * g] * rstd * gg[0] * silu(bflo(gw.x)), y1 = o[4 * g + 1] * rstd * gg[1] * silu(bfhi(gw.x));
                const float y2 = o[4 * g + 2] * rstd * gg[2] * silu(bflo(gw.y)), y3 = o[4 * g + 3] * rstd * gg[3] * silu(bfhi(gw.y));
                u32x2 wv; wv.x = cvtpk(y0, y1); wv.y = cvtpk(y2, y3); *(u32x2*)(yo + 8 * g) = wv;
            }
        }
        if (tb == 0) {
#pragma unroll
            for (int g = 0; g < 4; ++g) { u32x2 wv; wv.x = cvtpk(st[4 * g], st[4 * g + 1]); wv.y = cvtpk(st[4 * g + 2], st[4 * g + 3]);
                *(LAS u32x2*)(L + GL_ST + (dh * 32 + r32) * GS_PITCH + (8 * g + 4 * hh) * 2) = wv; }
        }
        LDS_SYNC();
    }
#undef GC_LOAD
}

constexpr int XA_PITCH = 528;
template <int PITCH, int I0, int N> DI void xattn_load(const bf16_t* src, int tid, u32x4 (&v)[N]) {
    const bf16_t* p = src + (size_t)(tid >> 5) * PITCH + (tid & 31) * 8;
#pragma unroll
    for (int i = 0; i < N; ++i) v[i] = *(const u32x4*)(p + (size_t)(I0 + i) * 16 * PITCH);
}
template <int I0, int N> DI void xattn_store(LAS char* img, int tid, const u32x4 (&v)[N]) {
    LAS char* d = img + (tid >> 5) * XA_PITCH + (tid & 31) * 16;
#pragma unroll
    for (int i = 0; i < N; ++i) *(LAS u32x4*)(d + (I0 + i) * 16 * XA_PITCH) = v[i];
}
DI void xattn_unit(const Frame& F, const bf16_t* CQ, const bf16_t* Kl, const bf16_t* VTl, bf16_t* O, int pm, int h) {
    LAS char* img = (LAS char*)F.lds;
    const int lane = F.lane, r32 = lane & 31, hh = lane >> 5, b = pm >> 3;
    const size_t tok = (size_t)pm * 256 + F.wave * 32 + r32;
    { u32x4 sk[16]; xattn_load<1024, 0, 16>(Kl + (size_t)b * 256 * 1024 + h * 256, F.tid, sk); xattn_store<0, 16>(img, F.tid, sk); }
    const bf16_t* qrow = CQ + tok * 1024 + h * 256 + 8 * hh;
    bf16x8 qn = *(const bf16x8*)qrow;
    LDS_SYNC();
    u32x4 sv0[8]; xattn_load<256, 0, 8>(VTl + (size_t)(b * 4 + h) * 256 * 256, F.tid, sv0);
    f32x16 acc[8];
#pragma unroll
    for (int kb = 0; kb < 8; ++kb)
#pragma unroll
        for (int r = 0; r < 16; ++r) acc[kb][r] = 0.f;
#pragma unroll 1
    for (int ks = 0; ks < 16; ++ks) {
        const bf16x8 q = qn;
        qn = *(const bf16x8*)(qrow + 16 * (ks < 15 ? ks + 1 : ks));
        const LAS char* kp = img + r32 * XA_PITCH + (16 * ks + 8 * hh) * 2;
#pragma unroll
        for (int kb = 0; kb < 8; ++kb) acc[kb] = MFMA32(*(LAS const bf16x8*)(kp + kb * 32 * XA_PITCH), q, acc[kb]);
    }
    float mx = -INFINITY;
#pragma unroll
    for (int kb = 0; kb < 8; ++kb)
#pragma unroll
        for (int r = 0; r < 16; ++r) mx = fmaxf(mx, acc[kb][r]);
    mx = fmaxf(mx, __shfl_xor(mx, 32));
    float sum = 0.f;
#pragma unroll
    for (int kb = 0; kb < 8; ++kb)
#pragma unroll
        for (int r = 0; r < 16; ++r) { const float p = fexp2(acc[kb][r] - mx); acc[kb][r] = p; sum += p; }
    sum += __shfl_xor(sum, 32);
    const float inv = 1.0f / sum;
    bf16x8 pf[8][2];
#pragma unroll
    for (int kb = 0; kb < 8; ++kb) {
        pf[kb][0] = pack8(acc[kb][0], acc[kb][1], acc[kb][2], acc[kb][3], acc[kb][4], acc[kb][5], acc[kb][6], acc[kb][7]);
        pf[kb][1] = pack8(acc[kb][8], acc[kb][9], acc[kb][10], acc[kb][11], acc[kb][12], acc[kb][13], acc[kb][14], acc[kb][15]);
    }
    LDS_SYNC();
    { u32x4 sv1[8]; xattn_load<256, 8, 8>(VTl + (size_t)(b * 4 + h) * 256 * 256, F.tid, sv1); xattn_store<0, 8>(img, F.tid, sv0); xattn_store<8, 8>(img, F.tid, sv1); }
    LDS_SYNC();
    bf16_t* orow = O + tok * 1024 + h * 256 + 4 * hh;
#pragma unroll 1
    for (int db = 0; db < 8; ++db) {
        f32x16 o;
#pragma unroll
        for (int r = 0; r < 16; ++r) o[r] = 0.f;
#pragma unroll
        for (int kb = 0; kb < 8; ++kb)
#pragma unroll
            for (int s2 = 0; s2 < 2; ++s2) {
                const LAS char* vp = img + (db * 32 + r32) * XA_PITCH + (32 * kb + 16 * s2 + 4 * hh) * 2;
                const bf16x8 vf = cat8(*(LAS const s16x4*)vp, *(LAS const s16x4*)(vp + 16));
                o = MFMA32(vf, pf[kb][s2], o);
            }
#pragma unroll
        for (int g = 0; g < 4; ++g) { u32x2 w; w.x = cvtpk(o[4 * g] * inv, o[4 * g + 1] * inv); w.y = cvtpk(o[4 * g + 2] * inv, o[4 * g + 3] * inv); *(u32x2*)(orow + 32 * db + 8 * g) = w; }
    }
    LDS_SYNC();
}

DI unsigned key_pack(float v, unsigned tag, unsigned mask) { const unsigned b = __float_as_uint(v); const unsigned mono = b ^ ((unsigned)((int)b >> 31) | 0x80000000u); return (mono & ~mask) | tag; }
DI float key_val(unsigned k, unsigned mask) { const unsigned mono = k & ~mask; const unsigned b = (mono & 0x80000000u) ? (mono ^ 0x80000000u) : ~mono; return __uint_as_float(b); }
#define CE(a, b) do { const unsigned _h = (a) > (b) ? (a) : (b); const unsigned _l = (a) > (b) ? (b) : (a); (a) = _h; (b) = _l; } while (0)
#define SORT16_DESC(v) do { CE(v[0], v[1]); CE(v[2], v[3]); CE(v[0], v[2]); CE(v[1], v[3]); CE(v[1], v[2]); CE(v[4], v[5]); CE(v[6], v[7]); CE(v[4], v[6]); CE(v[5], v[7]); CE(v[5], v[6]); CE(v[0], v[4]); CE(v[2], v[6]); CE(v[2], v[4]); CE(v[1], v[5]); CE(v[3], v[7]); CE(v[3], v[5]); CE(v[1], v[2]); CE(v[3], v[4]); CE(v[5], v[6]); CE(v[8], v[9]); CE(v[10], v[11]); CE(v[8], v[10]); CE(v[9], v[11]); CE(v[9], v[10]); CE(v[12], v[13]); CE(v[14], v[15]); CE(v[12], v[14]); CE(v[13], v[15]); CE(v[13], v[14]); CE(v[8], v[12]); CE(v[10], v[14]); CE(v[10], v[12]); CE(v[9], v[13]); CE(v[11], v[15]); CE(v[11], v[13]); CE(v[9], v[10]); CE(v[11], v[12]); CE(v[13], v[14]); CE(v[0], v[8]); CE(v[4], v[12]); CE(v[4], v[8]); CE(v[2], v[10]); CE(v[6], v[14]); CE(v[6], v[10]); CE(v[2], v[4]); CE(v[6], v[8]); CE(v[10], v[12]); CE(v[1], v[9]); CE(v[5], v[13]); CE(v[5], v[9]); CE(v[3], v[11]); CE(v[7], v[15]); CE(v[7], v[11]); CE(v[3], v[5]); CE(v[7], v[9]); CE(v[11], v[13]); CE(v[1], v[2]); CE(v[3], v[4]); CE(v[5], v[6]); CE(v[7], v[8]); CE(v[9], v[10]); CE(v[11], v[12]); CE(v[13], v[14]); } while (0)
#define BITONIC16_DESC(v) do { CE(v[0], v[8]); CE(v[1], v[9]); CE(v[2], v[10]); CE(v[3], v[11]); CE(v[4], v[12]); CE(v[5], v[13]); CE(v[6], v[14]); CE(v[7], v[15]); CE(v[0], v[4]); CE(v[1], v[5]); CE(v[2], v[6]); CE(v[3], v[7]); CE(v[8], v[12]); CE(v[9], v[13]); CE(v[10], v[14]); CE(v[11], v[15]); CE(v[0], v[2]); CE(v[1], v[3]); CE(v[4], v[6]); CE(v[5], v[7]); CE(v[8], v[10]); CE(v[9], v[11]); CE(v[12], v[14]); CE(v[13], v[15]); CE(v[0], v[1]); CE(v[2], v[3]); CE(v[4], v[5]); CE(v[6], v[7]); CE(v[8], v[9]); CE(v[10], v[11]); CE(v[12], v[13]); CE(v[14], v[15]); } while (0)
#define MERGE_TOP16(T, v) do { _Pragma("unroll") for (int _i = 0; _i < 16; ++_i) T[_i] = T[_i] > v[15 - _i] ? T[_i] : v[15 - _i]; BITONIC16_T(T); } while (0)
DI void bitonic16(unsigned (&v)[16]) { BITONIC16_DESC(v); }
#define BITONIC16_T(T) bitonic16(T)
DI void route_level1(const bf16_t* PQ, const bf16_t* SK  , int tile, int h, int lane, unsigned (&tpk)[2][16]) {
    const int r32 = lane & 31, hh = lane >> 5; const size_t m = (size_t)tile * 32 + r32;
    bf16x8 qfa[2][4];
#pragma unroll
    for (int p = 0; p < 2; ++p)
#pragma unroll
        for (int ks = 0; ks < 4; ++ks) qfa[p][ks] = *(const bf16x8*)(PQ + m * 1024 + h * 128 + p * 64 + 16 * ks + 8 * hh);
    bf16x8 an[4];
#define RT_LOADA(p_, nb_) do { const bf16_t* skp_ = SK + ((size_t)(h * 2 + (p_)) * 128) * 64; _Pragma("unroll") for (int ks_ = 0; ks_ < 4; ++ks_) an[ks_] = *(const bf16x8*)(skp_ + (size_t)((nb_) * 32 + r32) * 64 + 16 * ks_ + 8 * hh); } while (0)
    RT_LOADA(0, 0);
#pragma unroll
    for (int p = 0; p < 2; ++p) {
        unsigned T[16];
#pragma unroll
        for (int i = 0; i < 16; ++i) T[i] = 0u;
#pragma unroll 1
        for (int nb = 0; nb < 4; ++nb) {
            bf16x8 a[4];
#pragma unroll
            for (int ks = 0; ks < 4; ++ks) a[ks] = an[ks];
            if (nb < 3) RT_LOADA(p, nb + 1); else if (p == 0) RT_LOADA(1, 0);
            f32x16 acc;
#pragma unroll
            for (int r = 0; r < 16; ++r) acc[r] = 0.f;
#pragma unroll
            for (int ks = 0; ks < 4; ++ks) acc = MFMA32(a[ks], qfa[p][ks], acc);
            unsigned v[16];
#pragma unroll
            for (int r = 0; r < 16; ++r) v[r] = key_pack(acc[r], (unsigned)(nb * 32 + crow(r, hh)), 127u);
            SORT16_DESC(v);
            MERGE_TOP16(T, v);
        }
        unsigned pv[16];
#pragma unroll
        for (int i = 0; i < 16; ++i) pv[i] = (unsigned)__shfl_xor((int)T[i], 32);
        MERGE_TOP16(T, pv);
#pragma unroll
        for (int i = 0; i < 16; ++i) tpk[p][i] = T[i];
    }
#undef RT_LOADA
}
DI void route_level2(const unsigned (&tpk)[2][16], size_t m, int h, int lane, int* IDX, float* Gw, unsigned* SCL, const LAS unsigned* SCT  , LAS char* scr  ) {
    { u32x4 w0, w1, w2, w3;
#pragma unroll
      for (int q = 0; q < 4; ++q) {
          w0[q] = (tpk[0][4 * q] & 127u) | ((tpk[0][4 * q + 1] & 127u) << 8) | ((tpk[0][4 * q + 2] & 127u) << 16) | ((tpk[0][4 * q + 3] & 127u) << 24);
          w1[q] = (tpk[1][4 * q] & 127u) | ((tpk[1][4 * q + 1] & 127u) << 8) | ((tpk[1][4 * q + 2] & 127u) << 16) | ((tpk[1][4 * q + 3] & 127u) << 24); }
      (void)w2; (void)w3;
      *(LAS u32x4*)(scr + lane * 48) = w0; *(LAS u32x4*)(scr + lane * 48 + 16) = w1; }
    float av[16], bv[16];
#pragma unroll
    for (int i = 0; i < 16; ++i) { av[i] = key_val(tpk[0][i], 127u); bv[i] = key_val(tpk[1][i], 127u); }
    unsigned cv[16];
#pragma unroll
    for (int i = 0; i < 16; ++i) cv[i] = 0u;
#pragma unroll
    for (int i = 0; i < 16; ++i)
#pragma unroll
        for (int jj = 0; jj < 16; ++jj) if ((i + 1) * (jj + 1) <= 16) {
            unsigned x = key_pack(av[i] + bv[jj], (unsigned)(i * 16 + jj), 255u);
#pragma unroll
            for (int pos = (i + 1) * (jj + 1) - 1; pos < 16; ++pos) CE(cv[pos], x);
        }
    const float cmax = key_val(cv[0], 255u);
    float e[16]; float sum = 0.f;
#pragma unroll
    for (int k = 0; k < 16; ++k) { e[k] = fexp2((key_val(cv[k], 255u) - cmax) * LOG2E); sum += e[k]; }
    const float inv = 1.0f / sum;
    int id[16];
#pragma unroll
    for (int k = 0; k < 16; ++k) {
        const unsigned ij = cv[k] & 255u;
        const unsigned n0 = *(LAS const unsigned char*)(scr + lane * 48 + (ij >> 4)), n1 = *(LAS const unsigned char*)(scr + lane * 48 + 16 + (ij & 15u));
        id[k] = (int)(n0 * 128u + n1);
    }
    { int* ip = IDX + m * 128 + h * 16;
#pragma unroll
      for (int k = 0; k < 16; k += 4) *(int4*)(ip + k) = make_int4(id[k], id[k + 1], id[k + 2], id[k + 3]);
      if (SCT != nullptr) {
      unsigned* sp = SCL + m * 128 + h * 16;
#pragma unroll
      for (int k = 0; k < 16; k += 4) { u32x4 w;
#pragma unroll
          for (int q = 0; q < 4; ++q) w[q] = SCT[id[k + q]];
          *(u32x4*)(sp + k) = w; } }
      float* gp = Gw + m * 128 + h * 16;
#pragma unroll
      for (int k = 0; k < 16; k += 4) *(f32x4*)(gp + k) = (f32x4){e[k] * inv, e[k + 1] * inv, e[k + 2] * inv, e[k + 3] * inv}; }
}
DI void route_pair(const bf16_t* PQ, const bf16_t* SK, int* IDX, float* Gw, unsigned* SCL, const LAS unsigned* SCT, int tileA, int h, int lane, LAS char* scr) {
    unsigned tA[2][16], tB[2][16];
    route_level1(PQ, SK, tileA, h, lane, tA);
    route_level1(PQ, SK, tileA + 1, h, lane, tB);
    const bool hi = lane >= 32;
#pragma unroll
    for (int p = 0; p < 2; ++p)
#pragma unroll
        for (int i = 0; i < 16; ++i) tA[p][i] = hi ? tB[p][i] : tA[p][i];
    route_level2(tA, (size_t)(tileA + (hi ? 1 : 0)) * 32 + (lane & 31), h, lane, IDX, Gw, SCL, SCT, scr);
}

DI void route_heads(const bf16_t* PQ, const bf16_t* SK, int* IDX, float* Gw, int tile, int ha, int lane, LAS char* scr) {
    unsigned tA[2][16], tB[2][16];
    route_level1(PQ, SK, tile, ha, lane, tA);
    route_level1(PQ, SK, tile, ha + 1, lane, tB);
    const bool hi = lane >= 32;
#pragma unroll
    for (int p = 0; p < 2; ++p)
#pragma unroll
        for (int i = 0; i < 16; ++i) tA[p][i] = hi ? tB[p][i] : tA[p][i];
    route_level2(tA, (size_t)tile * 32 + (lane & 31), hi ? ha + 1 : ha, lane, IDX, Gw, nullptr, nullptr, scr);
}

#define FP4PAIR(w, bsel) __builtin_amdgcn_cvt_scalef32_pk_f32_fp4((w), 1.0f, (bsel))
typedef __bf16 bf16p_t __attribute__((ext_vector_type(2)));
#define FP4BF(w, bsel) __builtin_amdgcn_cvt_scalef32_pk_bf16_fp4((w), 1.0f, (bsel))
#define DOT2(accf, xw, ub) accf = __builtin_amdgcn_fdot2_f32_bf16(__builtin_bit_cast(bf16p_t, (xw)), (ub), accf, false)
typedef int v8i_t __attribute__((ext_vector_type(8)));
typedef short s16x2_t __attribute__((ext_vector_type(2)));
DI f32x4 mfma_x4u4(const u32x4 a, const u32x4 b, const f32x4 c) {
    const v8i_t aa = {(int)a.x, (int)a.y, (int)a.z, (int)a.w, 0, 0, 0, 0}, bb = {(int)b.x, (int)b.y, (int)b.z, (int)b.w, 0, 0, 0, 0};
    return __builtin_amdgcn_mfma_scale_f32_16x16x128_f8f6f4(aa, bb, c, 4, 4, 0, 0x7F7F7F7F, 0, 0x7F7F7F7F);
}
constexpr int PJ_NR = 1, PJ_T0 = 2;
constexpr int PJ_XS = 0, PJ_ZR = NWAVES * 1536, PJ_STG = PJ_ZR + 1024, PJ_UPITCH = 528, PJ_SCR = PJ_STG + NWAVES * 16 * PJ_UPITCH;
constexpr int PJ_FLG = PJ_SCR + PJ_NR * 3072;
static_assert(PJ_FLG + 32 <= LDS_BYTES - 64, "PEER phase LDS map");
constexpr int PJ_SCR0 = PJ_FLG + 32;
static_assert(PJ_SCR0 + NWAVES * 3072 <= LDS_BYTES - 64, "PEER phase LDS map");
#define PJ_TOK(t_) ((size_t)(F.bx + GRID * ((t_) >> 5)) * 32 + ((t_) & 31))
DI void pj_wait_tile(const Frame& F, int tile) {
    volatile LAS unsigned* fl = (volatile LAS unsigned*)(F.lds + PJ_FLG);
    const unsigned need = tile < PJ_T0 ? (unsigned)NWAVES : (unsigned)PJ_NR;
    while (fl[tile] < need) __builtin_amdgcn_s_sleep(2);
    asm volatile("" ::: "memory");
}
DI int pj_pop(const Frame& F) { int v = 0; if (F.lane == 0) v = (int)__atomic_fetch_add((LAS unsigned*)(F.lds + PJ_FLG) + 4, 1u, __ATOMIC_RELAXED); return __builtin_amdgcn_readfirstlane(v); }
DI void peer_u_stream(const Frame& F, const unsigned char* Ub, const unsigned* SCTg, const int* IDX, const float* Gw, const bf16_t* XB, const float* SS, int uw, float* cs) {
    const int lane = F.lane, j16 = lane & 15, kb = lane >> 4;
    LAS unsigned char* xs = F.lds + PJ_XS + uw * 1536;
    LAS unsigned char* zr = F.lds + PJ_ZR;
    { unsigned zz; asm volatile("v_mov_b32 %0, 0" : "=v"(zz)); *(LAS u32x4*)(zr + 16 * lane) = (u32x4){zz, zz, zz, zz}; }
    const LAS unsigned char* xrd = j16 < 3 ? xs + 512 * j16 + 16 * kb : zr;
    constexpr int UPITCH = PJ_UPITCH;
    LAS unsigned char* stg = F.lds + PJ_STG + uw * (16 * UPITCH);
    LAS unsigned char* stw = stg + (lane >> 5) * UPITCH + 16 * (lane & 31);
    const LAS unsigned char* strd = stg + j16 * UPITCH + 16 * kb;
    u32x4 UA[8], UB[8];
#define PU_ISSUE(buf, idv, sub) do { _Pragma("unroll") for (int i_ = 0; i_ < 8; ++i_) { const int e_ = __shfl(idv, (sub) * 16 + 2 * i_ + (lane >> 5)); \
            buf[i_] = *(const u32x4*)(Ub + (size_t)e_ * 512 + 16 * (lane & 31)); } } while (0)
#define PU_DOTS(buf, sub, dreg) do { f32x4 c_ = {0.f, 0.f, 0.f, 0.f}; asm volatile("" ::: "memory"); \
        _Pragma("unroll") for (int i_ = 0; i_ < 8; ++i_) *(LAS u32x4*)(stw + i_ * (2 * UPITCH)) = buf[i_];        \
        _Pragma("unroll") for (int s_ = 0; s_ < 8; ++s_) { const u32x4 xq_ = *(const LAS u32x4*)(xrd + 64 * s_), bq_ = *(const LAS u32x4*)(strd + 64 * s_); c_ = mfma_x4u4(xq_, bq_, c_); } \
        const float dv_ = __shfl(fmaf(c_[2], xs3, fmaf(c_[1], xs2, c_[0] * xs1)), j16); if (kb == (sub)) dreg = dv_; } while (0)
    int t = pj_pop(F);
    if (t >= 128) return;
    pj_wait_tile(F, t >> 5);
    size_t m = PJ_TOK(t);
    u32x4 xa = *(const u32x4*)(XB + m * 1024 + 16 * lane), xb = *(const u32x4*)(XB + m * 1024 + 16 * lane + 8);
    int id0 = IDX[m * 128 + lane], id1 = IDX[m * 128 + 64 + lane];
    float g0 = Gw[m * 128 + lane], g1 = Gw[m * 128 + 64 + lane];
    float ssl = lane < 16 ? SS[m * 16 + lane] : 0.f;
    PU_ISSUE(UA, id0, 0);
#pragma unroll 1
    for (int tnx = 0; t < 128; t = tnx) {
        unsigned xp[8];
#pragma unroll
        for (int i = 0; i < 4; ++i) { xp[i] = xa[i]; xp[4 + i] = xb[i]; }
        PU_ISSUE(UB, id0, 1);
        const unsigned sc0 = SCTg[id0], sc1 = SCTg[id1];
        float xs1, xs2, xs3;
        {
          float xr_[16]; float am = 0.f;
#pragma unroll
          for (int i = 0; i < 8; ++i) { xr_[2 * i] = bflo(xp[i]); xr_[2 * i + 1] = bfhi(xp[i]); am = fmaxf(am, fmaxf(fabsf(xr_[2 * i]), fabsf(xr_[2 * i + 1]))); }
          am = wave_max(am);
          int eb = (int)((__builtin_bit_cast(unsigned, am) >> 23) & 0xFFu); eb = eb < 40 ? 40 : eb;
          xs1 = __builtin_bit_cast(float, (unsigned)(eb - 1) << 23); xs2 = xs1 * 0.25f; xs3 = xs1 * 0.03125f;
#pragma unroll
          for (int t = 0; t < 3; ++t) {
              const float sc_ = t == 0 ? xs1 : t == 1 ? xs2 : xs3;
              u32x2 w;
#pragma unroll
              for (int hw = 0; hw < 2; ++hw) {
                  unsigned ww = 0;
                  ww = __builtin_amdgcn_cvt_scalef32_pk_fp4_f32(ww, xr_[8 * hw + 0], xr_[8 * hw + 1], sc_, 0); ww = __builtin_amdgcn_cvt_scalef32_pk_fp4_f32(ww, xr_[8 * hw + 2], xr_[8 * hw + 3], sc_, 1);
                  ww = __builtin_amdgcn_cvt_scalef32_pk_fp4_f32(ww, xr_[8 * hw + 4], xr_[8 * hw + 5], sc_, 2); ww = __builtin_amdgcn_cvt_scalef32_pk_fp4_f32(ww, xr_[8 * hw + 6], xr_[8 * hw + 7], sc_, 3);
                  w[hw] = ww;
                  if (t < 2) {
                      const f32x2 q0 = __builtin_amdgcn_cvt_scalef32_pk_f32_fp4(ww, sc_, 0), q1 = __builtin_amdgcn_cvt_scalef32_pk_f32_fp4(ww, sc_, 1), q2 = __builtin_amdgcn_cvt_scalef32_pk_f32_fp4(ww, sc_, 2), q3 = __builtin_amdgcn_cvt_scalef32_pk_f32_fp4(ww, sc_, 3);
                      xr_[8 * hw + 0] -= q0.x; xr_[8 * hw + 1] -= q0.y; xr_[8 * hw + 2] -= q1.x; xr_[8 * hw + 3] -= q1.y; xr_[8 * hw + 4] -= q2.x; xr_[8 * hw + 5] -= q2.y; xr_[8 * hw + 6] -= q3.x; xr_[8 * hw + 7] -= q3.y;
                  }
              }
              *(LAS u32x2*)(xs + 512 * t + 8 * lane) = w;
          }
        }
        tnx = pj_pop(F);
        const int tn = tnx < 128 ? tnx : t;
        pj_wait_tile(F, tn >> 5);
        const size_t mn = PJ_TOK(tn);
        const u32x4 nxa = *(const u32x4*)(XB + mn * 1024 + 16 * lane), nxb = *(const u32x4*)(XB + mn * 1024 + 16 * lane + 8);
        const int nid0 = IDX[mn * 128 + lane], nid1 = IDX[mn * 128 + 64 + lane];
        const float ng0 = Gw[mn * 128 + lane], ng1 = Gw[mn * 128 + 64 + lane];
        const float nssl = lane < 16 ? SS[mn * 16 + lane] : 0.f;
        const float rstd = 1.0f / sqrtf(wave_sum(ssl) * (1.0f / 1024.0f) + EPS);
        float d0 = 0.f, d1 = 0.f;
        PU_DOTS(UA, 0, d0); PU_ISSUE(UA, id0, 2);
        PU_DOTS(UB, 1, d0); PU_ISSUE(UB, id0, 3);
        PU_DOTS(UA, 2, d0); PU_ISSUE(UA, id1, 0);
        PU_DOTS(UB, 3, d0); PU_ISSUE(UB, id1, 1);
        PU_DOTS(UA, 0, d1); PU_ISSUE(UA, id1, 2);
        PU_DOTS(UB, 1, d1); PU_ISSUE(UB, id1, 3);
        PU_DOTS(UA, 2, d1); PU_ISSUE(UA, nid0, 0);
        PU_DOTS(UB, 3, d1);
        const float c0 = g0 * gelu_tanh(d0 * (bflo(sc0) * rstd)) * bfhi(sc0), c1 = g1 * gelu_tanh(d1 * (bflo(sc1) * rstd)) * bfhi(sc1);
        m = PJ_TOK(t); cs[m * 128 + lane] = c0; cs[m * 128 + 64 + lane] = c1;
        xa = nxa; xb = nxb; id0 = nid0; id1 = nid1; g0 = ng0; g1 = ng1; ssl = nssl;
    }
#undef PU_ISSUE
#undef PU_DOTS
}
DI void peer_v_pass(const Frame& F, const Args& args, bool last, const unsigned char* Vb, const int* IDX, bf16_t* XB, float* SS, const float* csw) {
    const int lane = F.lane;
    u32x2 A[16], B[16];
#define PW_ISSUE(buf, tab, idv, sub) do { _Pragma("unroll") for (int i_ = 0; i_ < 16; ++i_) { const int e_ = __builtin_amdgcn_readlane(idv, (sub) * 16 + i_); buf[i_] = *(const u32x2*)((tab) + (size_t)e_ * 512 + 8 * lane); } } while (0)
#define PW_ACCUM(buf, cv, sub) do { _Pragma("unroll") for (int i_ = 0; i_ < 16; ++i_) { \
            const float cf_ = __builtin_bit_cast(float, __builtin_amdgcn_readlane(__builtin_bit_cast(int, cv), (sub) * 16 + i_)); const f32x2 cf2_ = {cf_, cf_}; \
            _Pragma("unroll") for (int q_ = 0; q_ < 2; ++q_) { acc[4 * q_] += cf2_ * FP4PAIR(buf[i_][q_], 0); acc[4 * q_ + 1] += cf2_ * FP4PAIR(buf[i_][q_], 1); acc[4 * q_ + 2] += cf2_ * FP4PAIR(buf[i_][q_], 2); acc[4 * q_ + 3] += cf2_ * FP4PAIR(buf[i_][q_], 3); } } } while (0)
#define PV_TOK(t_) ((size_t)(F.bx + GRID * ((t_) >> 5)) * 32 + ((t_) & 31))
    const int t0 = F.wave * 16;
    size_t m = PV_TOK(t0);
    u32x4 xa = *(const u32x4*)(XB + m * 1024 + 16 * lane), xb = *(const u32x4*)(XB + m * 1024 + 16 * lane + 8);
    int id0 = IDX[m * 128 + lane], id1 = IDX[m * 128 + 64 + lane];
    PW_ISSUE(A, Vb, id0, 0);
#pragma unroll 1
    for (int it = 0; it < 16; ++it) {
        m = PV_TOK(t0 + it);
        unsigned xp[8];
#pragma unroll
        for (int i = 0; i < 4; ++i) { xp[i] = xa[i]; xp[4 + i] = xb[i]; }
        const float c0 = csw[m * 128 + lane], c1 = csw[m * 128 + 64 + lane];
        const size_t mn = PV_TOK(t0 + (it < 15 ? it + 1 : it));
        const u32x4 nxa = *(const u32x4*)(XB + mn * 1024 + 16 * lane), nxb = *(const u32x4*)(XB + mn * 1024 + 16 * lane + 8);
        const int nid0 = IDX[mn * 128 + lane], nid1 = IDX[mn * 128 + 64 + lane];
        f32x2 acc[8];
#pragma unroll
        for (int q = 0; q < 8; ++q) acc[q] = (f32x2){0.f, 0.f};
        PW_ISSUE(B, Vb, id0, 1); PW_ACCUM(A, c0, 0);
        PW_ISSUE(A, Vb, id0, 2); PW_ACCUM(B, c0, 1);
        PW_ISSUE(B, Vb, id0, 3); PW_ACCUM(A, c0, 2);
        PW_ISSUE(A, Vb, id1, 0); PW_ACCUM(B, c0, 3);
        PW_ISSUE(B, Vb, id1, 1); PW_ACCUM(A, c1, 0);
        PW_ISSUE(A, Vb, id1, 2); PW_ACCUM(B, c1, 1);
        PW_ISSUE(B, Vb, id1, 3); PW_ACCUM(A, c1, 2);
        PW_ISSUE(A, Vb, nid0, 0); PW_ACCUM(B, c1, 3);
        float xo[16]; float s = 0.f;
#pragma unroll
        for (int q = 0; q < 8; ++q) { xo[2 * q] = bflo(xp[q]) + acc[q].x; xo[2 * q + 1] = bfhi(xp[q]) + acc[q].y; }
        if (!last) {
            u32x4 w0, w1;
#pragma unroll
            for (int q = 0; q < 4; ++q) { w0[q] = cvtpk(xo[2 * q], xo[2 * q + 1]); w1[q] = cvtpk(xo[8 + 2 * q], xo[8 + 2 * q + 1]);
                s += (bflo(w0[q]) * bflo(w0[q]) + bfhi(w0[q]) * bfhi(w0[q])) + (bflo(w1[q]) * bflo(w1[q]) + bfhi(w1[q]) * bfhi(w1[q])); }
            s = wave_sum(s);
            *(u32x4*)(XB + (size_t)m * 1024 + 16 * lane) = w0; *(u32x4*)(XB + (size_t)m * 1024 + 16 * lane + 8) = w1;
            if (lane < 16) SS[(size_t)m * 16 + lane] = lane == 0 ? s : 0.f;
        } else {
#pragma unroll
            for (int q = 0; q < 16; ++q) s += xo[q] * xo[q];
            s = wave_sum(s);
            const float rf = 1.0f / sqrtf(s * (1.0f / 1024.0f) + EPS); const float* fg = INP(I_FINAL_G) + 16 * lane; float* xr = F.X + (size_t)m * 1024 + 16 * lane;
#pragma unroll
            for (int q = 0; q < 4; ++q) { const f32x4 gq = *(const f32x4*)(fg + 4 * q); *(f32x4*)(xr + 4 * q) = (f32x4){xo[4 * q], xo[4 * q + 1], xo[4 * q + 2], xo[4 * q + 3]} * rf * gq; }
        }
        xa = nxa; xb = nxb; id0 = nid0; id1 = nid1;
    }
#undef PV_TOK
#undef PW_ISSUE
#undef PW_ACCUM
}

constexpr int PPL = 7;
constexpr int NPHASE = 1 + DEPTH * PPL;
__global__ void __launch_bounds__(NTHR, 2) trunk_fwd(Args args) {
    extern __shared__ __attribute__((aligned(16))) unsigned char lds_raw[];
    Frame F;
    F.lds = (LAS unsigned char*)lds_raw;
    F.tid = threadIdx.x; F.lane = F.tid & 63; F.wave = __builtin_amdgcn_readfirstlane(F.tid >> 6);
    F.bx = blockIdx.x; F.gw = F.bx * NWAVES + F.wave;
    F.X = args.out; F.ws = args.ws;
    const int lo = args.ph_lo, hi = args.ph_hi;
#if MK_ONE_LAUNCH
    volatile LAS unsigned* bst = (volatile LAS unsigned*)(F.lds + LDS_BYTES - 64);
    if (F.tid < 16) bst[F.tid] = 0u;
    __syncthreads();
    const XcdBarrier gbar = xcd_barrier_post((unsigned*)(args.ws + WS_CTL) + 4096, bst);
    cg::this_grid().sync();
#endif
#define REFRESH() int t_ = threadIdx.x; asm volatile("" : "+v"(t_)); F.tid = t_; F.lane = t_ & 63; F.wave = __builtin_amdgcn_readfirstlane(t_ >> 6); \
    F.gw = F.bx * NWAVES + F.wave; size_t z_ = 0; asm volatile("" : "+s"(z_)); unsigned char* ws = args.ws + z_; F.ws = ws; \
    bf16_t* XB = (bf16_t*)(ws + WS_XB); float* SS = (float*)(ws + WS_SS); bf16_t* YC = (bf16_t*)(ws + WS_YCAT); bf16_t* PROJ = (bf16_t*)(ws + WS_PROJ); \
    bf16_t* CQ = PROJ; bf16_t* PP = (bf16_t*)(ws + WS_PROJ + 64 * MiB); int* IDX = (int*)(ws + WS_PROJ + 64 * MiB); float* GW = (float*)(ws + WS_PROJ + 80 * MiB); \
    bf16_t* Wl = (bf16_t*)(ws + WS_W + l * W_LAYER); bf16_t* Kl = (bf16_t*)(ws + WS_KMEM + (size_t)l * 16 * MiB); bf16_t* VTl = Kl + (size_t)4096 * 1024; \
    (void)XB; (void)SS; (void)YC; (void)PROJ; (void)CQ; (void)PP; (void)IDX; (void)GW; (void)Wl; (void)Kl; (void)VTl;
#pragma unroll 1
    for (int ph = lo; ph < hi; ++ph) {
        const int l = ph == 0 ? 0 : (ph - 1) / PPL, k = ph == 0 ? -1 : (ph - 1) % PPL;
        for (int rep = 0; rep < ((k == PROBE_REP_K) ? 2 : 1); ++rep) {
        if (rep) { WG_SYNC(); xcd_barrier(gbar); }
        switch (k) {
        case -1: if (EN(0)) { REFRESH(); p0_prologue(F, args); } break;
        case 0: case 3: case 5: if (EN(1)) {
            REFRESH();
            if (k == 0 && l == 0) {
#pragma unroll 1
                for (int l2 = 0; l2 < DEPTH; ++l2) {
                    bf16_t* W2 = (bf16_t*)(ws + WS_W + l2 * W_LAYER); bf16_t* K2 = (bf16_t*)(ws + WS_KMEM + (size_t)l2 * 16 * MiB);
                    pg8::Gemm g{(const bf16_t*)(ws + WS_MEMB), W2 + W_CKV / 2, 1024, 1024, 1024}; pg8::StaticOrder S; S.init(MMEM, 2048, F.G, (F.bx + 128 * l2) % F.G, 1024, 1024);
                    pg8::EpiKV E{K2, K2 + (size_t)4096 * 1024, (const float*)(ws + WS_RSTDM)};
                    pg8::gemm_phase<pg8::EpiKV, pg8::StaticOrder, true>(F.lds, g, S, E);
                }
            }
            const bf16_t* Bt = Wl + (k == 0 ? W_IN : k == 3 ? W_CQ : W_PQ) / 2; const int N = k == 0 ? NPROJ : 1024, ldc = k == 0 ? LDP : 1024;
            pg8::Gemm g{XB, Bt, 1024, 1024, 1024}; pg8::StaticOrder S; S.init(MTOK, N, F.G, F.bx, 1024, 1024);
            pg8::EpiBf16 E{k == 0 ? PROJ : CQ, ldc, SS, k == 3 ? 0.0625f * LOG2E : 1.0f, ldc};
            pg8::gemm_phase<pg8::EpiBf16, pg8::StaticOrder, true>(F.lds, g, S, E);
            if (k == 3) {
                pg8::Unit u;
                for (int i = 0; S.next(i, u); ++i) xattn_unit(F, CQ, Kl, VTl, YC, u.pm, u.pn);
            }
        } break;
        case 1: {
            REFRESH();
            if (F.bx < 64) { if (EN(2)) gla_chain(F, args, l, F.bx >> 2, F.bx & 3, PROJ, YC); }
            else {
                if (l == 0) {
                    const int wv = (F.bx - 64) * NWAVES + F.wave, nwv = (F.G - 64) * NWAVES;
                    transpose_list(F, args, (LAS float*)(F.lds + F.wave * 16384), wv, nwv, 1);
                    convert_tables(F, args, 0, wv, nwv); convert_tables(F, args, 1, wv, nwv);
                    WG_SYNC();
                }
                if (EN(3)) { for (int u = F.bx - 64; u < 256; u += F.G - 64) sgu_unit(F, args, l, u >> 4, u & 15, PROJ, YC); }
            }
            if (EN(4)) { LAS char* vl = (LAS char*)F.lds + F.wave * 8192; unsigned* ctr = (unsigned*)(ws + WS_CTL) + 15360 + 64 * l;
                for (;;) { int u0 = 0; if (F.lane == 0) u0 = (int)atomicAdd(ctr, 2u); u0 = __builtin_amdgcn_readfirstlane(u0); if (u0 >= BATCH * 8 * 32) break;
                    for (int u = u0; u < u0 + 2; ++u) sb_unit2(PROJ, YC, u >> 8, (u >> 5) & 7, u & 31, vl, F.lane); } }
        } break;
        case 2: case 4: if (EN(5)) {
            REFRESH();
            pg8::Gemm g{YC, Wl + (k == 2 ? W_OUT : W_CO) / 2, 1024, 1024, 1024}; pg8::StaticOrder S; S.init(MTOK, 1024, F.G, F.bx, 1024, 1024);
            pg8::EpiResid E{XB, SS};
            pg8::gemm_phase<pg8::EpiResid, pg8::StaticOrder, true>(F.lds, g, S, E);
        } break;
        default: if (EN(12)) {
            REFRESH();
            const unsigned char* Ub = ws + WS_TAB + (size_t)l * 16 * MiB; const unsigned char* Vb = Ub + 8 * MiB;
            const bf16_t* SK = (const bf16_t*)(ws + WS_SUBK) + (size_t)l * 8 * 2 * 128 * 64;
            const unsigned* SCTg = (const unsigned*)(ws + WS_TAB + 32 * MiB + (size_t)l * 65536);
            float* cs = (float*)(ws + WS_PROJ + 96 * MiB);
            if (F.tid < 8) ((volatile LAS unsigned*)(F.lds + PJ_FLG))[F.tid] = 0u;
            LDS_SYNC();
#pragma unroll 1
            for (int st = 0; st < PJ_T0; ++st) {
                unsigned tA[2][16];
                route_level1(CQ, SK, F.bx + GRID * st, F.wave, F.lane, tA);
                route_level2(tA, (size_t)(F.bx + GRID * st) * 32 + (F.lane & 31), F.wave, F.lane, IDX, GW, nullptr, nullptr, (LAS char*)F.lds + PJ_SCR0 + F.wave * 3072);
                asm volatile("s_waitcnt vmcnt(0)" ::: "memory");
                if (F.lane == 0) __atomic_fetch_add((LAS unsigned*)(F.lds + PJ_FLG) + st, 1u, __ATOMIC_RELAXED);
            }
            if (F.wave < PJ_NR) {
#pragma unroll 1
                for (int st = PJ_T0; st < 4; ++st) {
#pragma unroll 1
                    for (int hq = 0; hq < 8 / (2 * PJ_NR); ++hq) route_heads(CQ, SK, IDX, GW, F.bx + GRID * st, (8 / PJ_NR) * F.wave + 2 * hq, F.lane, (LAS char*)F.lds + PJ_SCR + F.wave * 3072);
                    asm volatile("s_waitcnt vmcnt(0)" ::: "memory");
                    if (F.lane == 0) __atomic_fetch_add((LAS unsigned*)(F.lds + PJ_FLG) + st, 1u, __ATOMIC_RELAXED);
                }
            }
            peer_u_stream(F, Ub, SCTg, IDX, GW, XB, SS, F.wave, cs);
            WG_SYNC();
            peer_v_pass(F, args, l == DEPTH - 1, Vb, IDX, XB, SS, cs);
        } break;
        }
        }
        WG_SYNC();
#if MK_ONE_LAUNCH
        if (ph + 1 < hi) xcd_barrier(gbar);
#endif
    }
#undef REFRESH
}

extern "C" void kernel_launch(void* const* d_in, const int* in_sizes, int n_in, void* d_out, int out_size, void* d_ws, size_t ws_size, hipStream_t stream) {
    static int grid = 0;
    if (grid == 0) {
        if (n_in != 22 || out_size != MTOK * DM || ws_size < WS_END) { fprintf(stderr, "kernel_launch: unexpected problem (n_in %d out %d ws %zu)\n", n_in, out_size, ws_size); grid = -1; return; }
        int dev = 0, cus = 0, per_cu = 0;
        if (hipGetDevice(&dev) != hipSuccess || hipDeviceGetAttribute(&cus, hipDeviceAttributeMultiprocessorCount, dev) != hipSuccess) { grid = -1; return; }
        if (hipFuncSetAttribute((const void*)trunk_fwd, hipFuncAttributeMaxDynamicSharedMemorySize, LDS_BYTES) != hipSuccess) { fprintf(stderr, "kernel_launch: hipFuncSetAttribute failed\n"); grid = -1; return; }
        if (hipOccupancyMaxActiveBlocksPerMultiprocessor(&per_cu, (const void*)trunk_fwd, NTHR, LDS_BYTES) != hipSuccess || per_cu < 1) { fprintf(stderr, "kernel_launch: occupancy query says %d\n", per_cu); (void)hipGetLastError(); grid = -1; return; }
        if (cus * per_cu < GRID) { fprintf(stderr, "kernel_launch: built for a %d-workgroup resident grid, this device holds %d\n", GRID, cus * per_cu); grid = -1; return; }
        grid = GRID;
    }
    if (grid < 0) return;
    Args a{};
    for (int i = 0; i < 22; ++i) a.in[i] = (const float*)d_in[i];
    a.out = (float*)d_out; a.ws = (unsigned char*)d_ws;
#if MK_ONE_LAUNCH
    if (hipMemsetAsync((char*)d_ws + WS_CTL, 0, 65536, stream) != hipSuccess) { fprintf(stderr, "kernel_launch: memset of the control words failed\n"); return; }
    a.ph_lo = 0; a.ph_hi = NPHASE;
    void* kargs[] = {&a};
    hipError_t e = hipLaunchCooperativeKernel((const void*)trunk_fwd, dim3(grid), dim3(NTHR), kargs, LDS_BYTES, stream);
    if (e != hipSuccess) fprintf(stderr, "cooperative launch failed: %s (grid %d)\n", hipGetErrorString(e), grid);
#else
    for (int p = 0; p < NPHASE; ++p) { a.ph_lo = p; a.ph_hi = p + 1; hipLaunchKernelGGL(trunk_fwd, dim3(grid), dim3(NTHR), LDS_BYTES, stream, a); }
#endif
}
```

Measured before the change: 2.478 ms.

## Use DPP reductions, permlane-coalesced stores, batched epilogue loads, and re-split PEER routing

```diff
diff --git a/kernel.hip b/kernel.hip
--- a/kernel.hip
+++ b/kernel.hip
@@ -66,10 +66,27 @@
 DI float frcp(float x) { return __builtin_amdgcn_rcpf(x); }
 DI float gelu_tanh(float x) { const float y2 = x * (1.5957691216057308f + 0.0713548162726009f * x * x); return x * frcp(1.f + fexp2(-y2 * LOG2E)); }
 DI float silu(float x) { return x * frcp(1.f + fexp2(-x * LOG2E)); }
+#define DPP_F(v_, ctrl_) __builtin_bit_cast(float, __builtin_amdgcn_update_dpp(0, __builtin_bit_cast(int, (v_)), (ctrl_), 0xF, 0xF, false))
 DI float wave_sum(float v) {
-#pragma unroll
-    for (int o = 1; o < 64; o <<= 1) v += __shfl_xor(v, o);
-    return v;
+    v += DPP_F(v, 0xB1); v += DPP_F(v, 0x4E); v += DPP_F(v, 0x141); v += DPP_F(v, 0x140);
+    const int vi = __builtin_bit_cast(int, v);
+    return (__builtin_bit_cast(float, __builtin_amdgcn_readlane(vi, 0)) + __builtin_bit_cast(float, __builtin_amdgcn_readlane(vi, 16)))
+         + (__builtin_bit_cast(float, __builtin_amdgcn_readlane(vi, 32)) + __builtin_bit_cast(float, __builtin_amdgcn_readlane(vi, 48)));
+}
+DI void pl32_pair(u32x2& a, u32x2& b) {
+    const auto r0 = __builtin_amdgcn_permlane32_swap(a.x, b.x, false, false); const auto r1 = __builtin_amdgcn_permlane32_swap(a.y, b.y, false, false);
+    a.x = r0[0]; b.x = r0[1]; a.y = r1[0]; b.y = r1[1];
+}
+DI void store_row32(bf16_t* rowbase  , int hh, u32x2 w0, u32x2 w1, u32x2 w2, u32x2 w3) {
+    pl32_pair(w0, w1); pl32_pair(w2, w3);
+    bf16_t* p = rowbase + 8 * hh;
+    *(u32x4*)p = (u32x4){w0.x, w0.y, w1.x, w1.y}; *(u32x4*)(p + 16) = (u32x4){w2.x, w2.y, w3.x, w3.y};
+}
+DI void load_row32(const bf16_t* rowbase, int hh, u32x2& w0, u32x2& w1, u32x2& w2, u32x2& w3) {
+    const bf16_t* p = rowbase + 8 * hh;
+    const u32x4 v0 = *(const u32x4*)p, v1 = *(const u32x4*)(p + 16);
+    w0 = (u32x2){v0.x, v0.y}; w1 = (u32x2){v0.z, v0.w}; w2 = (u32x2){v1.x, v1.y}; w3 = (u32x2){v1.z, v1.w};
+    pl32_pair(w0, w1); pl32_pair(w2, w3);
 }
 DI s16x4 vtr(LAS const char* p) { return __builtin_bit_cast(s16x4, __builtin_amdgcn_ds_read_tr16_b64_v4i16((LAS v4i16_t*)p)); }
 DI bf16x8 cat8(s16x4 lo, s16x4 hi) { return __builtin_shufflevector(lo, hi, 0, 1, 2, 3, 4, 5, 6, 7); }
@@ -131,12 +148,23 @@
     bf16_t* O; int ldc; const float* ss; float cscale; int ncols;
     DI void operator()(f32x4 (&acc)[2][2][4][2], const Unit& u, int wr, int wc, int fr, int fq) const {
         const int row0 = u.pm * BM + wr * 64 + fr, col0 = u.pn * BM + wc * 32 + 8 * fq;
+        float rsv[2][4];
+        { f32x4 pv[2][4];
+#pragma unroll
+          for (int ai = 0; ai < 2; ++ai)
+#pragma unroll
+              for (int m = 0; m < 4; ++m) pv[ai][m] = ss ? *(const f32x4*)(ss + (size_t)(row0 + ai * HALF + m * 16) * 16 + 4 * fq) : (f32x4){0.f, 0.f, 0.f, 0.f};
+#pragma unroll
+          for (int ai = 0; ai < 2; ++ai)
+#pragma unroll
+              for (int m = 0; m < 4; ++m) { float sq = (pv[ai][m][0] + pv[ai][m][1]) + (pv[ai][m][2] + pv[ai][m][3]); sq += __shfl_xor(sq, 16); sq += __shfl_xor(sq, 32);
+                  rsv[ai][m] = ss ? cscale * __builtin_amdgcn_rsqf(sq * (1.0f / 1024.0f) + EPS) : cscale; } }
 #pragma unroll
         for (int ai = 0; ai < 2; ++ai)
 #pragma unroll
             for (int m = 0; m < 4; ++m) {
                 const int row = row0 + ai * HALF + m * 16;
-                float rs = cscale; if (ss) rs *= row_rstd_from_ss(ss, row, fq);
+                const float rs = rsv[ai][m];
                 bf16_t* rowp = O + (size_t)row * ldc + col0;
 #pragma unroll
                 for (int bj = 0; bj < 2; ++bj) if (col0 + bj * HALF < ncols) {
@@ -151,11 +179,16 @@
     bf16_t* Kd; bf16_t* VT; const float* rvec;
     DI void operator()(f32x4 (&acc)[2][2][4][2], const Unit& u, int wr, int wc, int fr, int fq) const {
         const int row0 = u.pm * BM + wr * 64 + fr;
+        float rsv[2][4];
 #pragma unroll
         for (int ai = 0; ai < 2; ++ai)
 #pragma unroll
+            for (int m = 0; m < 4; ++m) rsv[ai][m] = rvec[row0 + ai * HALF + m * 16];
+#pragma unroll
+        for (int ai = 0; ai < 2; ++ai)
+#pragma unroll
             for (int m = 0; m < 4; ++m) {
-                const int row = row0 + ai * HALF + m * 16; const float rs = rvec[row];
+                const int row = row0 + ai * HALF + m * 16; const float rs = rsv[ai][m];
 #pragma unroll
                 for (int bj = 0; bj < 2; ++bj) {
                     const f32x4 v0 = acc[ai][bj][m][0] * rs, v1 = acc[ai][bj][m][1] * rs;
@@ -178,24 +211,35 @@
     bf16_t* XB; float* ss;
     DI void operator()(f32x4 (&acc)[2][2][4][2], const Unit& u, int wr, int wc, int fr, int fq) const {
         const int row0 = u.pm * BM + wr * 64 + fr, col0 = u.pn * BM + wc * 32 + 8 * fq;
-#pragma unroll
-        for (int ai = 0; ai < 2; ++ai)
+        float sv[2][4];
+#pragma unroll
+        for (int ai = 0; ai < 2; ++ai) {
+        u32x4 ov[4][2];
+#pragma unroll
+        for (int m = 0; m < 4; ++m)
+#pragma unroll
+            for (int bj = 0; bj < 2; ++bj) ov[m][bj] = *(const u32x4*)(XB + (size_t)(row0 + ai * HALF + m * 16) * 1024 + col0 + bj * HALF);
 #pragma unroll
             for (int m = 0; m < 4; ++m) {
                 const int row = row0 + ai * HALF + m * 16; float s = 0.f;
 #pragma unroll
                 for (int bj = 0; bj < 2; ++bj) {
                     const size_t off = (size_t)row * 1024 + col0 + bj * HALF;
-                    const u32x4 o = *(const u32x4*)(XB + off); const f32x4 a0 = acc[ai][bj][m][0], a1 = acc[ai][bj][m][1];
+                    const u32x4 o = ov[m][bj]; const f32x4 a0 = acc[ai][bj][m][0], a1 = acc[ai][bj][m][1];
                     u32x4 w; w.x = cvtpk(bflo(o.x) + a0[0], bfhi(o.x) + a0[1]); w.y = cvtpk(bflo(o.y) + a0[2], bfhi(o.y) + a0[3]);
                     w.z = cvtpk(bflo(o.z) + a1[0], bfhi(o.z) + a1[1]); w.w = cvtpk(bflo(o.w) + a1[2], bfhi(o.w) + a1[3]);
                     *(u32x4*)(XB + off) = w;
 #pragma unroll
                     for (int q = 0; q < 4; ++q) { const float x0 = bflo(w[q]), x1 = bfhi(w[q]); s += x0 * x0 + x1 * x1; }
                 }
-                s += __shfl_xor(s, 16); s += __shfl_xor(s, 32);
-                if (fq == 0) ss[(size_t)row * 16 + u.pn * 4 + wc] = s;
-            }
+                sv[ai][m] = s;
+            }
+        }
+#pragma unroll
+        for (int ai = 0; ai < 2; ++ai)
+#pragma unroll
+            for (int m = 0; m < 4; ++m) { float s = sv[ai][m]; s += __shfl_xor(s, 16); s += __shfl_xor(s, 32);
+                if (fq == 0) ss[(size_t)(row0 + ai * HALF + m * 16) * 16 + u.pn * 4 + wc] = s; }
     }
 };
 struct EpiSoftmax {
@@ -428,9 +472,10 @@
     return w;
 }
 DI float wave_max(float v) {
-#pragma unroll
-    for (int o = 1; o < 64; o <<= 1) v = fmaxf(v, __shfl_xor(v, o));
-    return v;
+    v = fmaxf(v, DPP_F(v, 0xB1)); v = fmaxf(v, DPP_F(v, 0x4E)); v = fmaxf(v, DPP_F(v, 0x141)); v = fmaxf(v, DPP_F(v, 0x140));
+    const int vi = __builtin_bit_cast(int, v);
+    return fmaxf(fmaxf(__builtin_bit_cast(float, __builtin_amdgcn_readlane(vi, 0)), __builtin_bit_cast(float, __builtin_amdgcn_readlane(vi, 16))),
+                 fmaxf(__builtin_bit_cast(float, __builtin_amdgcn_readlane(vi, 32)), __builtin_bit_cast(float, __builtin_amdgcn_readlane(vi, 48))));
 }
 DI void convert_tables(const Frame& F, const Args& args, int l, int wv, int nwv) {
     const float* gn = INP(I_NORM_FFN) + l * 1024 + 16 * F.lane;
@@ -535,14 +580,16 @@
       bf16_t* SK = (bf16_t*)(F.ws + WS_SUBK); const float* sk = INP(I_PEER_SK);
       for (int i = gt; i < DEPTH * 8 * 2 * 128 * 64; i += nthr) SK[i] = cvt1(sk[i]); }
     { float* SS = (float*)(F.ws + WS_SS); bf16_t* XB = (bf16_t*)(F.ws + WS_XB); const float* x = INP(I_X);
-      for (int m0 = F.gw; m0 < MTOK; m0 += 4 * F.NGW) {
-          f32x4 v[4][4];
-#pragma unroll
-          for (int i = 0; i < 4; ++i) { const f32x4* xr = (const f32x4*)(x + (size_t)(m0 + i * F.NGW) * 1024) + F.lane;
+      static_assert(MTOK % (NWAVES * GRID) == 0, "rows per wave");
+      constexpr int RPW = MTOK / (NWAVES * GRID);
+      for (int m0 = F.gw * RPW; m0 < (F.gw + 1) * RPW; m0 += 2) {
+          f32x4 v[2][4];
+#pragma unroll
+          for (int i = 0; i < 2; ++i) { const f32x4* xr = (const f32x4*)(x + (size_t)(m0 + i) * 1024) + F.lane;
 #pragma unroll
               for (int j = 0; j < 4; ++j) v[i][j] = xr[64 * j]; }
 #pragma unroll
-          for (int i = 0; i < 4; ++i) { const int m = m0 + i * F.NGW; float s = 0.f; u32x2 w[4];
+          for (int i = 0; i < 2; ++i) { const int m = m0 + i; float s = 0.f; u32x2 w[4];
 #pragma unroll
               for (int j = 0; j < 4; ++j) { w[j].x = cvtpk(v[i][j][0], v[i][j][1]); w[j].y = cvtpk(v[i][j][2], v[i][j][3]);
                   s += (bflo(w[j].x) * bflo(w[j].x) + bfhi(w[j].x) * bfhi(w[j].x)) + (bflo(w[j].y) * bflo(w[j].y) + bfhi(w[j].y) * bfhi(w[j].y)); }
@@ -629,14 +676,17 @@
 #undef SB_ZERO
 #undef SB_MATH
 #undef SB_LOAD_TILE
-    bf16_t* orow = YCAT + (rowbase + qa * 32 + q) * 1024 + h * 64 + 4 * hh;
+    bf16_t* orow = YCAT + (rowbase + qa * 32 + q) * 1024 + h * 64;
+    u32x2 wA0[4], wA1[4], wB0[4], wB1[4];
 #pragma unroll
     for (int g = 0; g < 4; ++g) {
-        u32x2 w0; w0.x = cvtpk(oA0[4 * g], oA0[4 * g + 1]); w0.y = cvtpk(oA0[4 * g + 2], oA0[4 * g + 3]); *(u32x2*)(orow + 8 * g) = w0;
-        u32x2 w1; w1.x = cvtpk(oA1[4 * g], oA1[4 * g + 1]); w1.y = cvtpk(oA1[4 * g + 2], oA1[4 * g + 3]); *(u32x2*)(orow + 32 + 8 * g) = w1;
-        u32x2 w2; w2.x = cvtpk(oB0[4 * g], oB0[4 * g + 1]); w2.y = cvtpk(oB0[4 * g + 2], oB0[4 * g + 3]); *(u32x2*)(orow + 32 * 1024 + 8 * g) = w2;
-        u32x2 w3; w3.x = cvtpk(oB1[4 * g], oB1[4 * g + 1]); w3.y = cvtpk(oB1[4 * g + 2], oB1[4 * g + 3]); *(u32x2*)(orow + 32 * 1024 + 32 + 8 * g) = w3;
-    }
+        wA0[g].x = cvtpk(oA0[4 * g], oA0[4 * g + 1]); wA0[g].y = cvtpk(oA0[4 * g + 2], oA0[4 * g + 3]);
+        wA1[g].x = cvtpk(oA1[4 * g], oA1[4 * g + 1]); wA1[g].y = cvtpk(oA1[4 * g + 2], oA1[4 * g + 3]);
+        wB0[g].x = cvtpk(oB0[4 * g], oB0[4 * g + 1]); wB0[g].y = cvtpk(oB0[4 * g + 2], oB0[4 * g + 3]);
+        wB1[g].x = cvtpk(oB1[4 * g], oB1[4 * g + 1]); wB1[g].y = cvtpk(oB1[4 * g + 2], oB1[4 * g + 3]);
+    }
+    store_row32(orow, hh, wA0[0], wA0[1], wA0[2], wA0[3]); store_row32(orow + 32, hh, wA1[0], wA1[1], wA1[2], wA1[3]);
+    store_row32(orow + 32 * 1024, hh, wB0[0], wB0[1], wB0[2], wB0[3]); store_row32(orow + 32 * 1024 + 32, hh, wB1[0], wB1[1], wB1[2], wB1[3]);
 }
 
 constexpr int SGV_PITCH = 576;
@@ -668,8 +718,7 @@
       for (int tb = 0; tb < 4; ++tb) {
           const int t = tb * 32 + r32;
           u32x2 uw[4];
-#pragma unroll
-          for (int gi = 0; gi < 4; ++gi) uw[gi] = *(const u32x2*)(PROJ + (m0 + t) * LDP + C_SGU + ch0 + 8 * gi);
+          load_row32(PROJ + (m0 + t) * LDP + C_SGU + g * 64 + db * 32, hh, uw[0], uw[1], uw[2], uw[3]);
           const float bt = bias[t];
           bf16x8 wfa[4][2];
 #pragma unroll
@@ -689,13 +738,14 @@
                   acc = MFMA32(vf, wfa[sb][ks], acc);
               }
           }
-          bf16_t* yo = YCAT + (m0 + t) * 1024 + 512 + ch0;
+          u32x2 yv[4];
 #pragma unroll
           for (int gi = 0; gi < 4; ++gi) {
               const float y0 = gelu_tanh(bflo(uw[gi].x)) * (acc[4 * gi] + bt), y1 = gelu_tanh(bfhi(uw[gi].x)) * (acc[4 * gi + 1] + bt);
               const float y2 = gelu_tanh(bflo(uw[gi].y)) * (acc[4 * gi + 2] + bt), y3 = gelu_tanh(bfhi(uw[gi].y)) * (acc[4 * gi + 3] + bt);
-              u32x2 wv; wv.x = cvtpk(y0, y1); wv.y = cvtpk(y2, y3); *(u32x2*)(yo + 8 * gi) = wv;
+              yv[gi].x = cvtpk(y0, y1); yv[gi].y = cvtpk(y2, y3);
           }
+          store_row32(YCAT + (m0 + t) * 1024 + 512 + g * 64 + db * 32, hh, yv[0], yv[1], yv[2], yv[3]);
       } }
     WG_SYNC();
 }
@@ -875,7 +925,7 @@
     LDS_SYNC();
     { u32x4 sv1[8]; xattn_load<256, 8, 8>(VTl + (size_t)(b * 4 + h) * 256 * 256, F.tid, sv1); xattn_store<0, 8>(img, F.tid, sv0); xattn_store<8, 8>(img, F.tid, sv1); }
     LDS_SYNC();
-    bf16_t* orow = O + tok * 1024 + h * 256 + 4 * hh;
+    bf16_t* orow = O + tok * 1024 + h * 256;
 #pragma unroll 1
     for (int db = 0; db < 8; ++db) {
         f32x16 o;
@@ -889,8 +939,10 @@
                 const bf16x8 vf = cat8(*(LAS const s16x4*)vp, *(LAS const s16x4*)(vp + 16));
                 o = MFMA32(vf, pf[kb][s2], o);
             }
-#pragma unroll
-        for (int g = 0; g < 4; ++g) { u32x2 w; w.x = cvtpk(o[4 * g] * inv, o[4 * g + 1] * inv); w.y = cvtpk(o[4 * g + 2] * inv, o[4 * g + 3] * inv); *(u32x2*)(orow + 32 * db + 8 * g) = w; }
+        u32x2 ow[4];
+#pragma unroll
+        for (int g = 0; g < 4; ++g) { ow[g].x = cvtpk(o[4 * g] * inv, o[4 * g + 1] * inv); ow[g].y = cvtpk(o[4 * g + 2] * inv, o[4 * g + 3] * inv); }
+        store_row32(orow + 32 * db, hh, ow[0], ow[1], ow[2], ow[3]);
     }
     LDS_SYNC();
 }
@@ -1035,7 +1087,7 @@
 #define PJ_TOK(t_) ((size_t)(F.bx + GRID * ((t_) >> 5)) * 32 + ((t_) & 31))
 DI void pj_wait_tile(const Frame& F, int tile) {
     volatile LAS unsigned* fl = (volatile LAS unsigned*)(F.lds + PJ_FLG);
-    const unsigned need = tile < PJ_T0 ? (unsigned)NWAVES : (unsigned)PJ_NR;
+    const unsigned need = tile < PJ_T0 ? 4u : (unsigned)PJ_NR;
     while (fl[tile] < need) __builtin_amdgcn_s_sleep(2);
     asm volatile("" ::: "memory");
 }
@@ -1056,7 +1108,10 @@
 #define PU_DOTS(buf, sub, dreg) do { f32x4 c_ = {0.f, 0.f, 0.f, 0.f}; asm volatile("" ::: "memory"); \
         _Pragma("unroll") for (int i_ = 0; i_ < 8; ++i_) *(LAS u32x4*)(stw + i_ * (2 * UPITCH)) = buf[i_];        \
         _Pragma("unroll") for (int s_ = 0; s_ < 8; ++s_) { const u32x4 xq_ = *(const LAS u32x4*)(xrd + 64 * s_), bq_ = *(const LAS u32x4*)(strd + 64 * s_); c_ = mfma_x4u4(xq_, bq_, c_); } \
-        const float dv_ = __shfl(fmaf(c_[2], xs3, fmaf(c_[1], xs2, c_[0] * xs1)), j16); if (kb == (sub)) dreg = dv_; } while (0)
+        __builtin_amdgcn_sched_group_barrier(0x100, 6, 0); \
+        _Pragma("unroll") for (int s_ = 0; s_ < 5; ++s_) { __builtin_amdgcn_sched_group_barrier(0x008, 1, 0); __builtin_amdgcn_sched_group_barrier(0x100, 2, 0); } \
+        __builtin_amdgcn_sched_group_barrier(0x008, 3, 0); \
+        dreg = fmaf(c_[2], xs3, fmaf(c_[1], xs2, c_[0] * xs1)); } while (0)
     int t = pj_pop(F);
     if (t >= 128) return;
     pj_wait_tile(F, t >> 5);
@@ -1108,15 +1163,21 @@
         const float ng0 = Gw[mn * 128 + lane], ng1 = Gw[mn * 128 + 64 + lane];
         const float nssl = lane < 16 ? SS[mn * 16 + lane] : 0.f;
         const float rstd = 1.0f / sqrtf(wave_sum(ssl) * (1.0f / 1024.0f) + EPS);
+        float dp[8];
+        PU_DOTS(UA, 0, dp[0]); PU_ISSUE(UA, id0, 2);
+        PU_DOTS(UB, 1, dp[1]); PU_ISSUE(UB, id0, 3);
+        PU_DOTS(UA, 2, dp[2]); PU_ISSUE(UA, id1, 0);
+        PU_DOTS(UB, 3, dp[3]); PU_ISSUE(UB, id1, 1);
+        PU_DOTS(UA, 0, dp[4]); PU_ISSUE(UA, id1, 2);
+        PU_DOTS(UB, 1, dp[5]); PU_ISSUE(UB, id1, 3);
+        PU_DOTS(UA, 2, dp[6]); PU_ISSUE(UA, nid0, 0);
+        PU_DOTS(UB, 3, dp[7]);
         float d0 = 0.f, d1 = 0.f;
-        PU_DOTS(UA, 0, d0); PU_ISSUE(UA, id0, 2);
-        PU_DOTS(UB, 1, d0); PU_ISSUE(UB, id0, 3);
-        PU_DOTS(UA, 2, d0); PU_ISSUE(UA, id1, 0);
-        PU_DOTS(UB, 3, d0); PU_ISSUE(UB, id1, 1);
-        PU_DOTS(UA, 0, d1); PU_ISSUE(UA, id1, 2);
-        PU_DOTS(UB, 1, d1); PU_ISSUE(UB, id1, 3);
-        PU_DOTS(UA, 2, d1); PU_ISSUE(UA, nid0, 0);
-        PU_DOTS(UB, 3, d1);
+        { float tv[8];
+#pragma unroll
+          for (int b_ = 0; b_ < 8; ++b_) tv[b_] = __shfl(dp[b_], j16);
+#pragma unroll
+          for (int b_ = 0; b_ < 4; ++b_) { if (kb == b_) { d0 = tv[b_]; d1 = tv[4 + b_]; } } }
         const float c0 = g0 * gelu_tanh(d0 * (bflo(sc0) * rstd)) * bfhi(sc0), c1 = g1 * gelu_tanh(d1 * (bflo(sc1) * rstd)) * bfhi(sc1);
         m = PJ_TOK(t); cs[m * 128 + lane] = c0; cs[m * 128 + 64 + lane] = c1;
         xa = nxa; xb = nxb; id0 = nid0; id1 = nid1; g0 = ng0; g1 = ng1; ssl = nssl;
@@ -1199,7 +1260,6 @@
     if (F.tid < 16) bst[F.tid] = 0u;
     __syncthreads();
     const XcdBarrier gbar = xcd_barrier_post((unsigned*)(args.ws + WS_CTL) + 4096, bst);
-    cg::this_grid().sync();
 #endif
 #define REFRESH() int t_ = threadIdx.x; asm volatile("" : "+v"(t_)); F.tid = t_; F.lane = t_ & 63; F.wave = __builtin_amdgcn_readfirstlane(t_ >> 6); \
     F.gw = F.bx * NWAVES + F.wave; size_t z_ = 0; asm volatile("" : "+s"(z_)); unsigned char* ws = args.ws + z_; F.ws = ws; \
@@ -1264,11 +1324,10 @@
             float* cs = (float*)(ws + WS_PROJ + 96 * MiB);
             if (F.tid < 8) ((volatile LAS unsigned*)(F.lds + PJ_FLG))[F.tid] = 0u;
             LDS_SYNC();
-#pragma unroll 1
-            for (int st = 0; st < PJ_T0; ++st) {
-                unsigned tA[2][16];
-                route_level1(CQ, SK, F.bx + GRID * st, F.wave, F.lane, tA);
-                route_level2(tA, (size_t)(F.bx + GRID * st) * 32 + (F.lane & 31), F.wave, F.lane, IDX, GW, nullptr, nullptr, (LAS char*)F.lds + PJ_SCR0 + F.wave * 3072);
+            {
+                static_assert(PJ_T0 == 2, "leading tiles: one per half of the workgroup");
+                const int st = F.wave >> 2;
+                route_heads(CQ, SK, IDX, GW, F.bx + GRID * st, 2 * (F.wave & 3), F.lane, (LAS char*)F.lds + PJ_SCR0 + F.wave * 3072);
                 asm volatile("s_waitcnt vmcnt(0)" ::: "memory");
                 if (F.lane == 0) __atomic_fetch_add((LAS unsigned*)(F.lds + PJ_FLG) + st, 1u, __ATOMIC_RELAXED);
             }
```

Measured after the change: 2.418 ms. 1.02x faster.
